# Kernel optimization log

Hardware: AMD Instinct MI355X
Metric: run time of the kernel (lower is better)

The kernel has to match this reference:

```python
"""Hybrid bidirectional encoder layer (Hymba-style parallel head groups) applied to two request batches with shared weights.

Inputs : x_prompt (BATCH, SEQ, D_MODEL), x_sample (DEC_BATCH, DEC_SEQ, D_MODEL), plus all layer weights.
Outputs: (y_prompt (BATCH, SEQ, D_MODEL), y_sample (DEC_BATCH, DEC_SEQ, D_MODEL)).

Per layer: h = RMSNorm(x); one combined input projection whose columns are split into
  [S5 input u | MLA query latent | MLA kv latent | MLA shared rotary key];
  head group A: bidirectional S5 diagonal complex SSM (groups of 16 channels, 64-dim state each) + GLU;
  head group B: multi-head latent attention with decoupled rotary key, dense bidirectional;
  each group output RMS-normalised, concatenated, one output projection, residual add;
  then RMSNorm -> gated MLP with centred depthwise conv (width 3) -> residual add.
Final RMSNorm.
"""
import math
import jax
import jax.numpy as jnp
from jax import lax


D_MODEL = 4096
BATCH = 2
SEQ = 8192
DEPTH = 1
DEC_BATCH = 2
DEC_SEQ = 4096

MIX_WIDTH = D_MODEL
SSM_WIDTH = MIX_WIDTH // 2
SSM_GROUP = 16
SSM_GROUPS = SSM_WIDTH // SSM_GROUP
SSM_STATE = 64
ATTN_WIDTH = MIX_WIDTH - SSM_WIDTH
V_HEAD_DIM = 128
N_HEADS = ATTN_WIDTH // V_HEAD_DIM
QK_NOPE_DIM = 128
QK_ROPE_DIM = 64
Q_LORA_RANK = 896
KV_LORA_RANK = 512
IN_COLS = SSM_WIDTH + Q_LORA_RANK + KV_LORA_RANK + QK_ROPE_DIM
D_FF = 11008
CONV_WIDTH = 3
Q_BLOCK = 128
ROPE_THETA = 10000.0
EPS = 1e-6


def rms_norm(x, g):
    xf = x.astype(jnp.float32)
    xf = xf * lax.rsqrt(jnp.mean(xf * xf, axis=-1, keepdims=True) + EPS)
    return (xf * g.astype(jnp.float32)).astype(x.dtype)


def rope_tables(length):
    inv = 1.0 / (ROPE_THETA ** (jnp.arange(0, QK_ROPE_DIM, 2, dtype=jnp.float32) / QK_ROPE_DIM))
    ang = jnp.arange(length, dtype=jnp.float32)[:, None] * inv[None, :]
    return jnp.cos(ang)[:, None, :], jnp.sin(ang)[:, None, :]


def apply_rope(x, cos, sin):
    xf = x.astype(jnp.float32)
    half = QK_ROPE_DIM // 2
    x1, x2 = xf[..., :half], xf[..., half:]
    return jnp.concatenate([x1 * cos - x2 * sin, x2 * cos + x1 * sin], axis=-1).astype(x.dtype)


def _ssm_combine(earlier, later):
    a_i, b_i = earlier
    a_j, b_j = later
    return a_j * a_i, a_j * b_i + b_j


def s5_mixer(u, a_re, a_im, b_re, b_im, c_re, c_im, log_dt, d_skip, glu_w):
    bsz, length, _ = u.shape
    uf = u.astype(jnp.float32).reshape(bsz, length, SSM_GROUPS, SSM_GROUP)
    lam = lax.complex(a_re.astype(jnp.float32), a_im.astype(jnp.float32))
    dt = jnp.exp(log_dt.astype(jnp.float32))[..., None]
    abar = jnp.exp(lam * dt)
    bmat = lax.complex(b_re.astype(jnp.float32), b_im.astype(jnp.float32))
    bbar = ((abar - 1.0) / lam)[..., None] * bmat
    cmat = lax.complex(c_re.astype(jnp.float32), c_im.astype(jnp.float32))
    uc = uf.astype(jnp.complex64)
    y = d_skip.astype(jnp.float32) * uf
    for direction in range(2):
        bu = jnp.einsum('blgh,gph->blgp', uc, bbar[direction])
        a_el = jnp.broadcast_to(abar[direction], bu.shape)
        _, states = lax.associative_scan(_ssm_combine, (a_el, bu), reverse=(direction == 1), axis=1)
        y = y + jnp.real(jnp.einsum('blgp,ghp->blgh', states, cmat[direction]))
    y = y.reshape(bsz, length, SSM_WIDTH).astype(u.dtype)
    g = jax.nn.gelu(y)
    return g * jax.nn.sigmoid(g @ glu_w)


def mla_mixer(q_lat, kv_lat, k_rope_raw, q_norm_g, w_q_up, kv_norm_g, w_kv_up):
    bsz, length, _ = q_lat.shape
    q = (rms_norm(q_lat, q_norm_g) @ w_q_up).reshape(bsz, length, N_HEADS, QK_NOPE_DIM + QK_ROPE_DIM)
    kv = (rms_norm(kv_lat, kv_norm_g) @ w_kv_up).reshape(bsz, length, N_HEADS, QK_NOPE_DIM + V_HEAD_DIM)
    cos, sin = rope_tables(length)
    q_nope = q[..., :QK_NOPE_DIM]
    q_rope = apply_rope(q[..., QK_NOPE_DIM:], cos, sin)
    k_nope = kv[..., :QK_NOPE_DIM]
    v = kv[..., QK_NOPE_DIM:]
    k_rope = apply_rope(k_rope_raw[:, :, None, :], cos, sin)[:, :, 0, :]
    qb = min(Q_BLOCK, length)
    nb = length // qb
    qn_blocks = q_nope.reshape(bsz, nb, qb, N_HEADS, QK_NOPE_DIM).swapaxes(0, 1)
    qr_blocks = q_rope.reshape(bsz, nb, qb, N_HEADS, QK_ROPE_DIM).swapaxes(0, 1)
    scale = (QK_NOPE_DIM + QK_ROPE_DIM) ** -0.5

    def attend(blk):
        qn, qr = blk
        s = jnp.einsum('bqhd,bkhd->bhqk', qn, k_nope) + jnp.einsum('bqhr,bkr->bhqk', qr, k_rope)
        p = jax.nn.softmax(s.astype(jnp.float32) * scale, axis=-1).astype(v.dtype)
        return jnp.einsum('bhqk,bkhd->bqhd', p, v)

    out = lax.map(attend, (qn_blocks, qr_blocks))
    return out.swapaxes(0, 1).reshape(bsz, length, ATTN_WIDTH)


def conv_ffn(h, w_up, w_gate, conv_w, conv_b, w_down):
    up = h @ w_up
    pad = jnp.pad(up, ((0, 0), (1, 1), (0, 0)))
    up = pad[:, :-2] * conv_w[0] + pad[:, 1:-1] * conv_w[1] + pad[:, 2:] * conv_w[2] + conv_b
    return (jax.nn.silu(up) * (h @ w_gate)) @ w_down


def encode(x, w_in, norm_mix_g, ssm_a_re, ssm_a_im, ssm_b_re, ssm_b_im, ssm_c_re, ssm_c_im,
           ssm_log_dt, ssm_d, ssm_glu_w, q_norm_g, w_q_up, kv_norm_g, w_kv_up, ssm_out_norm_g,
           attn_out_norm_g, w_out, norm_ffn_g, w_ffn_up, w_ffn_gate, ffn_conv_w, ffn_conv_b,
           w_ffn_down, norm_final_g):
    o1 = SSM_WIDTH
    o2 = o1 + Q_LORA_RANK
    o3 = o2 + KV_LORA_RANK
    for l in range(DEPTH):
        h = rms_norm(x, norm_mix_g[l])
        proj = h @ w_in[l]
        ssm_out = s5_mixer(proj[..., :o1], ssm_a_re[l], ssm_a_im[l], ssm_b_re[l], ssm_b_im[l],
                           ssm_c_re[l], ssm_c_im[l], ssm_log_dt[l], ssm_d[l], ssm_glu_w[l])
        attn_out = mla_mixer(proj[..., o1:o2], proj[..., o2:o3], proj[..., o3:],
                             q_norm_g[l], w_q_up[l], kv_norm_g[l], w_kv_up[l])
        merged = jnp.concatenate([rms_norm(ssm_out, ssm_out_norm_g[l]),
                                  rms_norm(attn_out, attn_out_norm_g[l])], axis=-1)
        x = x + merged @ w_out[l]
        x = x + conv_ffn(rms_norm(x, norm_ffn_g[l]), w_ffn_up[l], w_ffn_gate[l],
                         ffn_conv_w[l], ffn_conv_b[l], w_ffn_down[l])
    return rms_norm(x, norm_final_g)


def setup_inputs(seed: int = 0) -> dict:
    key = jax.random.key(seed)
    ks = jax.random.split(key, 32)
    f32 = jnp.float32

    def nrm(k, shape, scale):
        return jax.random.normal(k, shape, f32) * scale

    def gain(k, shape):
        return 1.0 + 0.02 * jax.random.normal(k, shape, f32)

    a_re = -0.5 + 0.01 * jax.random.normal(ks[4], (DEPTH, 2, SSM_GROUPS, SSM_STATE), f32)
    a_im = math.pi * jnp.arange(SSM_STATE, dtype=f32) + 0.01 * jax.random.normal(ks[5], (DEPTH, 2, SSM_GROUPS, SSM_STATE), f32)
    log_dt = jax.random.uniform(ks[10], (DEPTH, 2, SSM_GROUPS), f32, math.log(0.001), math.log(0.1))
    return {
        'x_prompt': jax.random.normal(ks[0], (BATCH, SEQ, D_MODEL), f32),
        'x_sample': jax.random.normal(ks[1], (DEC_BATCH, DEC_SEQ, D_MODEL), f32),
        'w_in': nrm(ks[2], (DEPTH, D_MODEL, IN_COLS), D_MODEL ** -0.5),
        'norm_mix_g': gain(ks[3], (DEPTH, D_MODEL)),
        'ssm_a_re': a_re,
        'ssm_a_im': a_im,
        'ssm_b_re': nrm(ks[6], (DEPTH, 2, SSM_GROUPS, SSM_STATE, SSM_GROUP), (2 * SSM_GROUP) ** -0.5),
        'ssm_b_im': nrm(ks[7], (DEPTH, 2, SSM_GROUPS, SSM_STATE, SSM_GROUP), (2 * SSM_GROUP) ** -0.5),
        'ssm_c_re': nrm(ks[8], (DEPTH, 2, SSM_GROUPS, SSM_GROUP, SSM_STATE), (2 * SSM_STATE) ** -0.5),
        'ssm_c_im': nrm(ks[9], (DEPTH, 2, SSM_GROUPS, SSM_GROUP, SSM_STATE), (2 * SSM_STATE) ** -0.5),
        'ssm_log_dt': log_dt,
        'ssm_d': nrm(ks[11], (DEPTH, SSM_GROUPS, SSM_GROUP), 1.0),
        'ssm_glu_w': nrm(ks[12], (DEPTH, SSM_WIDTH, SSM_WIDTH), SSM_WIDTH ** -0.5),
        'q_norm_g': gain(ks[13], (DEPTH, Q_LORA_RANK)),
        'w_q_up': nrm(ks[14], (DEPTH, Q_LORA_RANK, N_HEADS * (QK_NOPE_DIM + QK_ROPE_DIM)), Q_LORA_RANK ** -0.5),
        'kv_norm_g': gain(ks[15], (DEPTH, KV_LORA_RANK)),
        'w_kv_up': nrm(ks[16], (DEPTH, KV_LORA_RANK, N_HEADS * (QK_NOPE_DIM + V_HEAD_DIM)), KV_LORA_RANK ** -0.5),
        'ssm_out_norm_g': gain(ks[17], (DEPTH, SSM_WIDTH)),
        'attn_out_norm_g': gain(ks[18], (DEPTH, ATTN_WIDTH)),
        'w_out': nrm(ks[19], (DEPTH, MIX_WIDTH, D_MODEL), MIX_WIDTH ** -0.5),
        'norm_ffn_g': gain(ks[20], (DEPTH, D_MODEL)),
        'w_ffn_up': nrm(ks[21], (DEPTH, D_MODEL, D_FF), D_MODEL ** -0.5),
        'w_ffn_gate': nrm(ks[22], (DEPTH, D_MODEL, D_FF), D_MODEL ** -0.5),
        'ffn_conv_w': nrm(ks[23], (DEPTH, CONV_WIDTH, D_FF), CONV_WIDTH ** -0.5),
        'ffn_conv_b': nrm(ks[24], (DEPTH, D_FF), 0.02),
        'w_ffn_down': nrm(ks[25], (DEPTH, D_FF, D_MODEL), D_FF ** -0.5),
        'norm_final_g': gain(ks[26], (D_MODEL,)),
    }


def reference(x_prompt, x_sample, w_in, norm_mix_g, ssm_a_re, ssm_a_im, ssm_b_re, ssm_b_im,
              ssm_c_re, ssm_c_im, ssm_log_dt, ssm_d, ssm_glu_w, q_norm_g, w_q_up, kv_norm_g,
              w_kv_up, ssm_out_norm_g, attn_out_norm_g, w_out, norm_ffn_g, w_ffn_up, w_ffn_gate,
              ffn_conv_w, ffn_conv_b, w_ffn_down, norm_final_g):
    y_prompt = encode(x_prompt, w_in, norm_mix_g, ssm_a_re, ssm_a_im, ssm_b_re, ssm_b_im, ssm_c_re,
                      ssm_c_im, ssm_log_dt, ssm_d, ssm_glu_w, q_norm_g, w_q_up, kv_norm_g, w_kv_up,
                      ssm_out_norm_g, attn_out_norm_g, w_out, norm_ffn_g, w_ffn_up, w_ffn_gate,
                      ffn_conv_w, ffn_conv_b, w_ffn_down, norm_final_g)
    y_sample = encode(x_sample, w_in, norm_mix_g, ssm_a_re, ssm_a_im, ssm_b_re, ssm_b_im, ssm_c_re,
                      ssm_c_im, ssm_log_dt, ssm_d, ssm_glu_w, q_norm_g, w_q_up, kv_norm_g, w_kv_up,
                      ssm_out_norm_g, attn_out_norm_g, w_out, norm_ffn_g, w_ffn_up, w_ffn_gate,
                      ffn_conv_w, ffn_conv_b, w_ffn_down, norm_final_g)
    return (y_prompt, y_sample)
```

## Files before the change

kernel.hip:

```cpp
#include <hip/hip_runtime.h>
#include <hip/hip_bf16.h>
#include <cstdio>
#include <cstdint>

namespace pg8 {
#define PG8_LAS __attribute__((address_space(3)))
typedef unsigned short bf16_t;
typedef short bf16x8 __attribute__((ext_vector_type(8)));
typedef float f32x4 __attribute__((ext_vector_type(4)));
typedef float f32x2 __attribute__((ext_vector_type(2)));
typedef unsigned u32x4 __attribute__((ext_vector_type(4)));
typedef unsigned u32x2 __attribute__((ext_vector_type(2)));
constexpr int BM = 256, BK = 64, HALF = 128, HTB = HALF * BK * 2  , STAGE_BYTES = 8 * HTB, NXCD = 8, WGM = 8;

__host__ __device__ __forceinline__ int lds_byte(int r, int c) { const int st = (r >> 4) * 2 + (c >> 5), rr = r & 15, cc = c & 31, ob = rr * 64 + cc * 2; return st * 1024 + (ob ^ (((ob >> 9) & 1) << 5)); }
__host__ __device__ __forceinline__ void stage_rc(int b, int& R, int& C) { const int st = b / 1024, sb = b % 1024, swz = sb ^ (((sb >> 9) & 1) << 5); R = (st >> 1) * 16 + swz / 64; C = (st & 1) * 32 + (swz % 64) / 2; }
__host__ __device__ __forceinline__ int perm32(int rho) { const int n = rho >> 4, i = rho & 15; return 8 * (i >> 2) + 4 * n + (i & 3); }

struct Unit { int pm, pn; };
struct Gemm { const bf16_t* A; const bf16_t* Bt; int lda, ldb, K; };

struct StaticOrder {
    int nM, nN, nwg, G, c;
    __host__ __device__ void init(int M, int N, int G_, int c_) { nM = M / BM; nN = N / BM; nwg = nM * nN; G = G_; c = c_; }
    __host__ __device__ bool next(int i, Unit& u) const {
        const long L = (long)i * G + c; if (L >= nwg) return false;
        int wgid = (int)L; { const int q = nwg / NXCD, r = nwg % NXCD, xcd = wgid % NXCD, off = wgid / NXCD; wgid = (xcd < r ? xcd * (q + 1) : r * (q + 1) + (xcd - r) * q) + off; }
        const int nig = WGM * nN, gid = wgid / nig, fm = gid * WGM, gsz = (nM - fm) < WGM ? (nM - fm) : WGM;
        u.pm = fm + ((wgid % nig) % gsz); u.pn = (wgid % nig) / gsz; return true;
    }
};
struct ZeroOrder { int n, G, c; __host__ __device__ bool next(int i, Unit& u) const { const long L = (long)i * G + c; if (L >= n) return false; u.pm = 0; u.pn = 0; return true; } };
struct GroupOrder {
    int n, per, G, c;
    __host__ __device__ bool next(int i, Unit& u) const { const long L = (long)i * G + c; if (L >= n) return false; u.pm = (int)L; u.pn = (int)L / per; return true; }
};

__device__ __forceinline__ unsigned cvt_pk_bf16(float lo, float hi) { unsigned r; asm volatile("v_cvt_pk_bf16_f32 %0, %1, %2" : "=v"(r) : "v"(lo), "v"(hi)); return r; }
__device__ __forceinline__ u32x4 pack8(const f32x4 a, const f32x4 b) { u32x4 w; w.x = cvt_pk_bf16(a[0], a[1]); w.y = cvt_pk_bf16(a[2], a[3]); w.z = cvt_pk_bf16(b[0], b[1]); w.w = cvt_pk_bf16(b[2], b[3]); return w; }

template <class Epi, class Sched>
__device__ __forceinline__ void gemm_phase(PG8_LAS unsigned char* lds, const Gemm g, const Sched& S, const Epi& E) {
    int tid_l = threadIdx.x; asm volatile("" : "+v"(tid_l));
    const int tid = tid_l, wid = __builtin_amdgcn_readfirstlane(tid >> 6), lane = tid & 63, wr = wid >> 2, wc = wid & 3, fr = lane & 15, fq = lane >> 4;
    const int K = g.K, nt = K / BK;
    unsigned voffA[2], voffB[2];
#pragma unroll
    for (int i = 0; i < 2; ++i) { int R, C; stage_rc(tid * 16 + i * 8192, R, C); const int Rb = Epi::PERM ? ((R & ~31) + perm32(R & 31)) : R;
        voffA[i] = (unsigned)(R * g.lda + C) * 2u; voffB[i] = (unsigned)(Rb * g.ldb + C) * 2u; }
    asm volatile("" : "+v"(voffA[0]), "+v"(voffA[1]), "+v"(voffB[0]), "+v"(voffB[1]));
    const size_t kstep = (size_t)(BK * 2);
    const size_t hstepA = (size_t)HALF * g.lda * 2, hstepB = (size_t)HALF * g.ldb * 2;
    const size_t tstepA = 2 * hstepA, tstepB = 2 * hstepB;
    const unsigned ldsw = (unsigned)wid * 1024u;
    const int aoff = lds_byte(wr * 64 + fr, fq * 8), boff = lds_byte(wc * 32 + fr, fq * 8);
#define PG8_SA(b, h) (((b) * 2 + (h)) * HTB)
#define PG8_SB(b, h) ((4 + (b) * 2 + (h)) * HTB)
#define PG8_STAGE(bufoff, gbase, voff) do { _Pragma("unroll") for (int _i = 0; _i < 2; ++_i) \
        __builtin_amdgcn_global_load_lds((const unsigned*)((const char*)(gbase) + (voff)[_i]), (PG8_LAS unsigned*)(lds + (bufoff) + ldsw + _i * 8192), 16, 0, 0); } while (0)
#define PG8_LDA(dst, b, h) do { _Pragma("unroll") for (int m = 0; m < 4; ++m) _Pragma("unroll") for (int k = 0; k < 2; ++k) dst[m][k] = *(const PG8_LAS bf16x8*)(lds + PG8_SA(b, h) + aoff + m * 2048 + k * 1024); } while (0)
#define PG8_LDB(dst, b, h) do { _Pragma("unroll") for (int n = 0; n < 2; ++n) _Pragma("unroll") for (int k = 0; k < 2; ++k) dst[n][k] = *(const PG8_LAS bf16x8*)(lds + PG8_SB(b, h) + boff + n * 2048 + k * 1024); } while (0)
#define PG8_MMA(ai, bj, At, Bt) do { __builtin_amdgcn_s_setprio(1); _Pragma("unroll") for (int m = 0; m < 4; ++m) _Pragma("unroll") for (int n = 0; n < 2; ++n) _Pragma("unroll") for (int k = 0; k < 2; ++k) \
        acc[ai][bj][m][n] = __builtin_amdgcn_mfma_f32_16x16x32_bf16(Bt[n][k], At[m][k], acc[ai][bj][m][n], 0, 0, 0); __builtin_amdgcn_s_setprio(0); } while (0)
#define PG8_WAIT_V(n) asm volatile("s_waitcnt vmcnt(" #n ")" ::: "memory")
#define PG8_WAIT_L(n) asm volatile("s_waitcnt lgkmcnt(" #n ")" ::: "memory")
#define PG8_BAR __builtin_amdgcn_s_barrier()
#define PG8_SCHED __builtin_amdgcn_sched_barrier(0)
    Unit cur, nxt; int ui = 0;
    if (!S.next(0, cur)) return;
    f32x4 acc[2][2][4][2];
#pragma unroll
    for (int a = 0; a < 2; ++a)
#pragma unroll
        for (int b = 0; b < 2; ++b)
#pragma unroll
            for (int m = 0; m < 4; ++m)
#pragma unroll
                for (int n = 0; n < 2; ++n) acc[a][b][m][n] = (f32x4){0.f, 0.f, 0.f, 0.f};
    bf16x8 At[4][2], B0[2][2], B1[2][2];
    const char* cA = (const char*)g.A + (size_t)cur.pm * tstepA; const char* cB = (const char*)g.Bt + (size_t)cur.pn * tstepB;
    PG8_STAGE(PG8_SB(0, 0), cB, voffB); PG8_STAGE(PG8_SB(0, 1), cB + hstepB, voffB); PG8_STAGE(PG8_SA(0, 0), cA, voffA); PG8_STAGE(PG8_SA(0, 1), cA + hstepA, voffA);
    if (wr == 1) PG8_BAR;
    PG8_WAIT_V(2); PG8_BAR;
    PG8_STAGE(PG8_SB(1, 0), cB + kstep, voffB); PG8_STAGE(PG8_SA(1, 0), cA + kstep, voffA); PG8_STAGE(PG8_SB(1, 1), cB + hstepB + kstep, voffB);
    PG8_WAIT_V(6); PG8_BAR;
    for (;;) {
        const bool has_next = S.next(ui + 1, nxt);
        const char* nA = has_next ? (const char*)g.A + (size_t)nxt.pm * tstepA : cA; const char* nB = has_next ? (const char*)g.Bt + (size_t)nxt.pn * tstepB : cB;
#pragma unroll 1
        for (int t = 0; t < nt; t += 2) {
            const bool last = (t == nt - 2);
            if constexpr (Epi::MIDK) { if (t == (nt >> 1)) E.midk(acc, cur, wr, fr); }
            const char* a1 = cA + (size_t)(t + 1) * kstep;
            const char* a2 = last ? nA : cA + (size_t)(t + 2) * kstep; const char* b2 = last ? nB : cB + (size_t)(t + 2) * kstep;
            const char* a3 = a2 + kstep; const char* b3 = b2 + kstep;
            PG8_LDB(B0, 0, 0); PG8_LDB(B1, 0, 1); PG8_SCHED; PG8_LDA(At, 0, 0); PG8_STAGE(PG8_SA(1, 1), a1 + hstepA, voffA);
            PG8_WAIT_V(8); PG8_WAIT_L(0); PG8_BAR; PG8_MMA(0, 0, At, B0); PG8_MMA(0, 1, At, B1); PG8_BAR; PG8_SCHED;
            PG8_LDA(At, 0, 1); PG8_STAGE(PG8_SB(0, 0), b2, voffB); PG8_STAGE(PG8_SB(0, 1), b2 + hstepB, voffB); PG8_STAGE(PG8_SA(0, 0), a2, voffA);
            PG8_WAIT_V(8); PG8_WAIT_L(0); PG8_BAR; PG8_MMA(1, 0, At, B0); PG8_MMA(1, 1, At, B1); PG8_BAR; PG8_SCHED;
            PG8_LDB(B0, 1, 0); PG8_LDB(B1, 1, 1); PG8_SCHED; PG8_LDA(At, 1, 0); PG8_STAGE(PG8_SA(0, 1), a2 + hstepA, voffA);
            PG8_WAIT_V(8); PG8_WAIT_L(0); PG8_BAR; PG8_MMA(0, 0, At, B0); PG8_MMA(0, 1, At, B1); PG8_BAR; PG8_SCHED;
            PG8_LDA(At, 1, 1); PG8_STAGE(PG8_SB(1, 0), b3, voffB); PG8_STAGE(PG8_SB(1, 1), b3 + hstepB, voffB); PG8_STAGE(PG8_SA(1, 0), a3, voffA);
            PG8_WAIT_V(8); PG8_WAIT_L(0); PG8_BAR; PG8_MMA(1, 0, At, B0); PG8_MMA(1, 1, At, B1); PG8_BAR; PG8_SCHED;
        }
        if (wr == 0) PG8_BAR;
        E(acc, cur, wr, wc, fr, fq);
        if (!has_next) break;
#pragma unroll
        for (int a = 0; a < 2; ++a)
#pragma unroll
            for (int b = 0; b < 2; ++b)
#pragma unroll
                for (int m = 0; m < 4; ++m)
#pragma unroll
                    for (int n = 0; n < 2; ++n) acc[a][b][m][n] = (f32x4){0.f, 0.f, 0.f, 0.f};
        cur = nxt; cA = nA; cB = nB; ++ui;
        if (wr == 1) PG8_BAR;
    }
    PG8_WAIT_V(0);
    PG8_BAR;
#undef PG8_SA
#undef PG8_SB
#undef PG8_STAGE
#undef PG8_LDA
#undef PG8_LDB
#undef PG8_MMA
#undef PG8_WAIT_V
#undef PG8_WAIT_L
#undef PG8_BAR
#undef PG8_SCHED
}
}

constexpr int T = 24576, DM = 4096, DFF = 11008;
constexpr int NCHUNK = T / 16;
constexpr int QLAT = 896, KVLAT = 512, QW = 3072, KVW = 4096, MIXW = 2048;
constexpr float EPS = 1e-6f;
__device__ __forceinline__ int pos_of(int r) { return r < 16384 ? (r & 8191) : (r & 4095); }
__device__ __forceinline__ int len_of(int r) { return r < 16384 ? 8192 : 4096; }

typedef unsigned short bf16;
#define GAS __attribute__((address_space(1)))
#define LAS __attribute__((address_space(3)))
typedef unsigned v4u __attribute__((ext_vector_type(4)));
typedef unsigned v2u __attribute__((ext_vector_type(2)));
typedef float f32x4 __attribute__((ext_vector_type(4)));
typedef float f32x2 __attribute__((ext_vector_type(2)));
typedef short bf16x8 __attribute__((ext_vector_type(8)));

__device__ __forceinline__ unsigned f2bf(float f) { unsigned u = __builtin_bit_cast(unsigned, f); return (u + 0x7fffu + ((u >> 16) & 1u)) >> 16; }
__device__ __forceinline__ unsigned pk2(float lo, float hi) { return f2bf(lo) | (f2bf(hi) << 16); }
__device__ __forceinline__ float bf2f(unsigned short b) { return __builtin_bit_cast(float, (unsigned)b << 16); }
__device__ __forceinline__ float bflo(unsigned w) { return __builtin_bit_cast(float, w << 16); }
__device__ __forceinline__ float bfhi(unsigned w) { return __builtin_bit_cast(float, w & 0xffff0000u); }
__device__ __forceinline__ float sigmoidf_fast(float x) { return __builtin_amdgcn_rcpf(1.0f + __builtin_amdgcn_exp2f(-1.4426950408889634f * x)); }
__device__ __forceinline__ float gelu_tanh(float y) { const float in = 1.5957691216057308f * (y + 0.044715f * y * y * y); return y * sigmoidf_fast(in); }

namespace pg8 {
#define EPI_ROWS const int row0 = u.pm * 256 + wr * 64 + fr
__device__ __forceinline__ float sq8(const f32x4 a, const f32x4 b) { return (a[0] * a[0] + a[1] * a[1]) + (a[2] * a[2] + a[3] * a[3]) + (b[0] * b[0] + b[1] * b[1]) + (b[2] * b[2] + b[3] * b[3]); }
__device__ __forceinline__ float red_fq(float s) { s += __shfl_xor(s, 16); s += __shfl_xor(s, 32); return s; }

__device__ __forceinline__ f32x4 rope4(const f32x4 v, const f32x4 cs) { f32x4 o; o[0] = v[0] * cs[0] - v[1] * cs[1]; o[1] = v[1] * cs[0] + v[0] * cs[1]; o[2] = v[2] * cs[2] - v[3] * cs[3]; o[3] = v[3] * cs[2] + v[2] * cs[3]; return o; }

#define LAUNDER(p) asm volatile("" : "+v"(p))
struct EpiNull { static constexpr bool PERM = true, MIDK = false;
    __device__ __forceinline__ void midk(f32x4 (&)[2][2][4][2], const Unit&, int, int) const {}
    __device__ __forceinline__ void operator()(const f32x4 (&acc)[2][2][4][2], const Unit& u, int wr, int wc, int fr, int fq) const {
#pragma unroll
        for (int ai = 0; ai < 2; ++ai)
#pragma unroll
            for (int bj = 0; bj < 2; ++bj)
                asm volatile("" :: "v"(acc[ai][bj][0][0]), "v"(acc[ai][bj][0][1]), "v"(acc[ai][bj][1][0]), "v"(acc[ai][bj][1][1]), "v"(acc[ai][bj][2][0]), "v"(acc[ai][bj][2][1]), "v"(acc[ai][bj][3][0]), "v"(acc[ai][bj][3][1]));
    } };
struct EpiWin {
    static constexpr bool PERM = true, MIDK = false;
    const float* rstd_x; bf16_t* X; bf16_t* qlat; bf16_t* kvlat; bf16_t* krope; float* stQ; float* stKV; const float* ropetab;
    __device__ __forceinline__ void midk(f32x4 (&)[2][2][4][2], const Unit&, int, int) const {}
    __device__ __forceinline__ void operator()(const f32x4 (&acc)[2][2][4][2], const Unit& u, int wr, int wc, int fr, int fq) const {
        EPI_ROWS; const int tile = u.pn;
        const GAS float* rsp = (const GAS float*)(rstd_x + row0); LAUNDER(rsp);
        if (tile < 8) {
            const int c0 = tile * 256 + wc * 32 + 8 * fq;
            GAS bf16_t* xp0 = (GAS bf16_t*)X + ((size_t)((c0 >> 4) * NCHUNK + (row0 >> 4)) * 512 + 256 + (row0 & 15) * 16 + (c0 & 15)); LAUNDER(xp0);
#pragma unroll
            for (int ai = 0; ai < 2; ++ai)
#pragma unroll
                for (int m = 0; m < 4; ++m) { const float rs = rsp[ai * 128 + m * 16];
#pragma unroll
                    for (int bj = 0; bj < 2; ++bj)
                        *(GAS u32x4*)(xp0 + ((size_t)(bj * 8) * NCHUNK + ai * 8 + m) * 512) = pack8(acc[ai][bj][m][0] * rs, acc[ai][bj][m][1] * rs); }
        } else if (tile < 14) {
            const bool isq = tile < 12; const int tl = isq ? tile - 8 : tile - 12; const int ld = isq ? QLAT : KVLAT;
            const int c0 = tl * 256 + wc * 32 + 8 * fq;
            GAS bf16_t* op = (GAS bf16_t*)(isq ? qlat : kvlat) + (size_t)row0 * ld + c0; GAS float* sp = (GAS float*)(isq ? stQ + (size_t)row0 * 16 : stKV + (size_t)row0 * 8) + tl * 4 + wc; LAUNDER(op); LAUNDER(sp);
#pragma unroll
            for (int ai = 0; ai < 2; ++ai)
#pragma unroll
                for (int m = 0; m < 4; ++m) { const float rs = rsp[ai * 128 + m * 16]; float ss = 0.f;
#pragma unroll
                    for (int bj = 0; bj < 2; ++bj) { const f32x4 v0 = acc[ai][bj][m][0] * rs, v1 = acc[ai][bj][m][1] * rs; ss += sq8(v0, v1);
                        if (c0 + bj * 128 < ld) *(GAS u32x4*)(op + (size_t)(ai * 128 + m * 16) * ld + bj * 128) = pack8(v0, v1); }
                    ss = red_fq(ss); if (fq == 0) sp[(size_t)(ai * 128 + m * 16) * (isq ? 16 : 8)] = ss; }
        } else {
            if (wc < 2) { const int c = wc * 32 + 8 * fq;
                GAS bf16_t* op = (GAS bf16_t*)krope + (size_t)row0 * 64 + c; LAUNDER(op);
#pragma unroll
                for (int ai = 0; ai < 2; ++ai)
#pragma unroll
                    for (int m = 0; m < 4; ++m) { const int row = row0 + ai * 128 + m * 16; const float rs = rsp[ai * 128 + m * 16]; const int pos = pos_of(row);
                        const f32x4 cs0 = *(const GAS f32x4*)((const GAS float*)ropetab + (size_t)pos * 64 + c), cs1 = *(const GAS f32x4*)((const GAS float*)ropetab + (size_t)pos * 64 + c + 4);
                        const f32x4 v0 = rope4(acc[ai][0][m][0] * rs, cs0), v1 = rope4(acc[ai][0][m][1] * rs, cs1);
                        *(GAS u32x4*)(op + (size_t)(ai * 128 + m * 16) * 64) = pack8(v0, v1); } }
        }
    }
};
struct EpiSsm1 {
    static constexpr bool PERM = true, MIDK = false;
    bf16_t* X;
    __device__ __forceinline__ void midk(f32x4 (&)[2][2][4][2], const Unit&, int, int) const {}
    __device__ __forceinline__ void operator()(const f32x4 (&acc)[2][2][4][2], const Unit& u, int wr, int wc, int fr, int fq) const {
        EPI_ROWS; GAS bf16_t* op = (GAS bf16_t*)X + (size_t)row0 * 512 + wc * 32 + 8 * fq; LAUNDER(op);
#pragma unroll
        for (int ai = 0; ai < 2; ++ai)
#pragma unroll
            for (int m = 0; m < 4; ++m)
#pragma unroll
                for (int bj = 0; bj < 2; ++bj) *(GAS u32x4*)(op + (size_t)(ai * 128 + m * 16) * 512 + bj * 128) = pack8(acc[ai][bj][m][0], acc[ai][bj][m][1]);
    }
};
struct EpiSsm2 {
    static constexpr bool PERM = true, MIDK = false;
    bf16_t* gact;
    __device__ __forceinline__ void midk(f32x4 (&)[2][2][4][2], const Unit&, int, int) const {}
    __device__ __forceinline__ void operator()(const f32x4 (&acc)[2][2][4][2], const Unit& u, int wr, int wc, int fr, int fq) const {
        EPI_ROWS; const int g = u.pn; const int c0 = wc * 32 + 8 * fq;
        GAS bf16_t* op = (GAS bf16_t*)gact + ((size_t)(row0 - g * NCHUNK) * 16 + (c0 >> 4)) * MIXW + g * 16 + (c0 & 15); LAUNDER(op);
#pragma unroll
        for (int ai = 0; ai < 2; ++ai)
#pragma unroll
            for (int m = 0; m < 4; ++m)
#pragma unroll
                for (int bj = 0; bj < 2; ++bj) { f32x4 v0 = acc[ai][bj][m][0], v1 = acc[ai][bj][m][1];
#pragma unroll
                    for (int e = 0; e < 4; ++e) { v0[e] = gelu_tanh(v0[e]); v1[e] = gelu_tanh(v1[e]); }
                    *(GAS u32x4*)(op + ((size_t)(ai * 128 + m * 16) * 16 + bj * 8) * MIXW) = pack8(v0, v1); }
    }
};
struct EpiQ {
    static constexpr bool PERM = true, MIDK = false;
    const float* rstd_q; bf16_t* q; const float* ropetab;
    __device__ __forceinline__ void midk(f32x4 (&)[2][2][4][2], const Unit&, int, int) const {}
    __device__ __forceinline__ void operator()(const f32x4 (&acc)[2][2][4][2], const Unit& u, int wr, int wc, int fr, int fq) const {
        EPI_ROWS; const GAS float* rsp = (const GAS float*)(rstd_q + row0); GAS bf16_t* op = (GAS bf16_t*)q + (size_t)row0 * QW + u.pn * 256 + wc * 32 + 8 * fq; LAUNDER(rsp); LAUNDER(op);
#pragma unroll
        for (int ai = 0; ai < 2; ++ai)
#pragma unroll
            for (int m = 0; m < 4; ++m) { const int row = row0 + ai * 128 + m * 16; const float rs = rsp[ai * 128 + m * 16]; const int pos = pos_of(row);
#pragma unroll
                for (int bj = 0; bj < 2; ++bj) { const int strip = 8 * u.pn + 4 * bj + wc, s6 = strip % 6;
                    f32x4 v0 = acc[ai][bj][m][0] * rs, v1 = acc[ai][bj][m][1] * rs;
                    if (s6 >= 4) { const int pc = (s6 - 4) * 32 + 8 * fq;
                        const f32x4 cs0 = *(const GAS f32x4*)((const GAS float*)ropetab + (size_t)pos * 64 + pc), cs1 = *(const GAS f32x4*)((const GAS float*)ropetab + (size_t)pos * 64 + pc + 4);
                        v0 = rope4(v0, cs0); v1 = rope4(v1, cs1); }
                    *(GAS u32x4*)(op + (size_t)(ai * 128 + m * 16) * QW + bj * 128) = pack8(v0, v1); } }
    }
};
struct EpiKV {
    static constexpr bool PERM = true, MIDK = false;
    const float* rstd_kv; bf16_t* kv;
    __device__ __forceinline__ void midk(f32x4 (&)[2][2][4][2], const Unit&, int, int) const {}
    __device__ __forceinline__ void operator()(const f32x4 (&acc)[2][2][4][2], const Unit& u, int wr, int wc, int fr, int fq) const {
        EPI_ROWS; const GAS float* rsp = (const GAS float*)(rstd_kv + row0); GAS bf16_t* op = (GAS bf16_t*)kv + (size_t)row0 * KVW + u.pn * 256 + wc * 32 + 8 * fq; LAUNDER(rsp); LAUNDER(op);
#pragma unroll
        for (int ai = 0; ai < 2; ++ai)
#pragma unroll
            for (int m = 0; m < 4; ++m) { const float rs = rsp[ai * 128 + m * 16];
#pragma unroll
                for (int bj = 0; bj < 2; ++bj) *(GAS u32x4*)(op + (size_t)(ai * 128 + m * 16) * KVW + bj * 128) = pack8(acc[ai][bj][m][0] * rs, acc[ai][bj][m][1] * rs); }
    }
};
struct EpiGlu {
    static constexpr bool PERM = true, MIDK = false;
    const bf16_t* gact; bf16_t* merged; float* stA;
    __device__ __forceinline__ void midk(f32x4 (&)[2][2][4][2], const Unit&, int, int) const {}
    __device__ __forceinline__ void operator()(const f32x4 (&acc)[2][2][4][2], const Unit& u, int wr, int wc, int fr, int fq) const {
        EPI_ROWS; const int c0 = u.pn * 256 + wc * 32 + 8 * fq;
        const GAS bf16_t* gp = (const GAS bf16_t*)gact + (size_t)row0 * MIXW + c0; GAS bf16_t* op = (GAS bf16_t*)merged + (size_t)row0 * DM + c0; GAS float* sp = (GAS float*)stA + (size_t)row0 * 32 + u.pn * 4 + wc; LAUNDER(gp); LAUNDER(op); LAUNDER(sp);
#pragma unroll
        for (int ai = 0; ai < 2; ++ai)
#pragma unroll
            for (int m = 0; m < 4; ++m) { float ss = 0.f;
#pragma unroll
                for (int bj = 0; bj < 2; ++bj) {
                    const u32x4 gw = *(const GAS u32x4*)(gp + (size_t)(ai * 128 + m * 16) * MIXW + bj * 128);
                    f32x4 v0, v1; const f32x4 a0 = acc[ai][bj][m][0], a1 = acc[ai][bj][m][1];
                    v0[0] = bflo(gw.x) * sigmoidf_fast(a0[0]); v0[1] = bfhi(gw.x) * sigmoidf_fast(a0[1]); v0[2] = bflo(gw.y) * sigmoidf_fast(a0[2]); v0[3] = bfhi(gw.y) * sigmoidf_fast(a0[3]);
                    v1[0] = bflo(gw.z) * sigmoidf_fast(a1[0]); v1[1] = bfhi(gw.z) * sigmoidf_fast(a1[1]); v1[2] = bflo(gw.w) * sigmoidf_fast(a1[2]); v1[3] = bfhi(gw.w) * sigmoidf_fast(a1[3]);
                    ss += sq8(v0, v1);
                    *(GAS u32x4*)(op + (size_t)(ai * 128 + m * 16) * DM + bj * 128) = pack8(v0, v1); }
                ss = red_fq(ss); if (fq == 0) sp[(size_t)(ai * 128 + m * 16) * 32] = ss; }
    }
};
struct EpiWout {
    static constexpr bool PERM = true, MIDK = true;
    const float* xp; const float* xs; const float* r2; const float* ratio; float* xres; bf16_t* x1b; float* stA;
    __device__ __forceinline__ void midk(f32x4 (&acc)[2][2][4][2], const Unit& u, int wr, int fr) const {
        EPI_ROWS; const GAS float* rp = (const GAS float*)(ratio + row0); LAUNDER(rp);
#pragma unroll
        for (int ai = 0; ai < 2; ++ai)
#pragma unroll
            for (int m = 0; m < 4; ++m) { const float rt = rp[ai * 128 + m * 16];
#pragma unroll
                for (int bj = 0; bj < 2; ++bj)
#pragma unroll
                    for (int n = 0; n < 2; ++n) acc[ai][bj][m][n] *= rt; }
    }
    __device__ __forceinline__ void operator()(const f32x4 (&acc)[2][2][4][2], const Unit& u, int wr, int wc, int fr, int fq) const {
        EPI_ROWS; const int c0 = u.pn * 256 + wc * 32 + 8 * fq; const int rowt = u.pm * 256;
        const GAS float* xin = (const GAS float*)(rowt < 16384 ? xp + (size_t)row0 * DM : xs + (size_t)(row0 - 16384) * DM) + c0;
        const GAS float* rsp = (const GAS float*)(r2 + row0); GAS float* xo = (GAS float*)xres + (size_t)row0 * DM + c0; GAS bf16_t* bo = (GAS bf16_t*)x1b + (size_t)row0 * DM + c0; GAS float* sp = (GAS float*)stA + (size_t)row0 * 64 + u.pn * 4 + wc;
        LAUNDER(xin); LAUNDER(rsp); LAUNDER(xo); LAUNDER(bo); LAUNDER(sp);
#pragma unroll
        for (int ai = 0; ai < 2; ++ai)
#pragma unroll
            for (int m = 0; m < 4; ++m) { const float rs = rsp[ai * 128 + m * 16]; float ss = 0.f; const size_t ro = (size_t)(ai * 128 + m * 16) * DM;
#pragma unroll
                for (int bj = 0; bj < 2; ++bj) {
                    const f32x4 v0 = *(const GAS f32x4*)(xin + ro + bj * 128) + acc[ai][bj][m][0] * rs, v1 = *(const GAS f32x4*)(xin + ro + bj * 128 + 4) + acc[ai][bj][m][1] * rs;
                    ss += sq8(v0, v1);
                    *(GAS f32x4*)(xo + ro + bj * 128) = v0; *(GAS f32x4*)(xo + ro + bj * 128 + 4) = v1;
                    *(GAS u32x4*)(bo + ro + bj * 128) = pack8(v0, v1); }
                ss = red_fq(ss); if (fq == 0) sp[(size_t)(ai * 128 + m * 16) * 64] = ss; }
    }
};
__device__ __forceinline__ float dpp_ror1(float v) { return __builtin_bit_cast(float, __builtin_amdgcn_update_dpp(0, __builtin_bit_cast(int, v), 0x121, 0xf, 0xf, false)); }
__device__ __forceinline__ float dpp_rol1(float v) { return __builtin_bit_cast(float, __builtin_amdgcn_update_dpp(0, __builtin_bit_cast(int, v), 0x12f, 0xf, 0xf, false)); }
struct EpiFfnA {
    static constexpr bool PERM = true, MIDK = false;
    const float* rstd; int row_base; bf16_t* act; bf16_t* halo_up; bf16_t* halo_gate; const float* cw; const float* cb;
    __device__ __forceinline__ void midk(f32x4 (&)[2][2][4][2], const Unit&, int, int) const {}
    __device__ __forceinline__ void operator()(const f32x4 (&acc)[2][2][4][2], const Unit& u, int wr, int wc, int fr, int fq) const {
        EPI_ROWS; const int f0 = u.pn * 128 + wc * 32 + 8 * fq;
        const GAS float* rsp = (const GAS float*)(rstd + row_base + row0); GAS bf16_t* actp = (GAS bf16_t*)act + (size_t)row0 * DFF + f0;
        const int strip0 = u.pm * 4 + wr;
        GAS bf16_t* hup_p = (GAS bf16_t*)halo_up + (size_t)strip0 * 4 * DFF + f0; GAS bf16_t* hg_p = (GAS bf16_t*)halo_gate + (size_t)strip0 * 2 * DFF + f0;
        const GAS float* cwp = (const GAS float*)(cw + f0); const GAS float* cbp = (const GAS float*)(cb + f0);
        asm volatile("" : "+v"(rsp), "+v"(actp), "+v"(hup_p), "+v"(hg_p), "+v"(cwp), "+v"(cbp));
#pragma unroll
        for (int ai = 0; ai < 2; ++ai) {
            float rs[4];
#pragma unroll
            for (int m = 0; m < 4; ++m) rs[m] = rsp[ai * 128 + m * 16];
#pragma unroll
            for (int n = 0; n < 2; ++n) {
                const f32x4 w0 = *(const GAS f32x4*)(cwp + 4 * n), w1 = *(const GAS f32x4*)(cwp + DFF + 4 * n), w2 = *(const GAS f32x4*)(cwp + 2 * DFF + 4 * n), wb = *(const GAS f32x4*)(cbp + 4 * n);
                f32x4 res[4], Uu[4];
#pragma unroll
                for (int e = 0; e < 4; ++e) {
                    float U[4], R[4], L[4];
#pragma unroll
                    for (int m = 0; m < 4; ++m) { U[m] = acc[ai][0][m][n][e] * rs[m]; R[m] = dpp_ror1(U[m]); L[m] = dpp_rol1(U[m]); Uu[m][e] = U[m]; }
#pragma unroll
                    for (int m = 0; m < 4; ++m) {
                        const float prev = (fr == 0) ? R[m > 0 ? m - 1 : 0] : R[m];
                        const float next = (fr == 15) ? L[m < 3 ? m + 1 : 3] : L[m];
                        const float cv = w0[e] * prev + w1[e] * U[m] + w2[e] * next + wb[e];
                        res[m][e] = cv * sigmoidf_fast(cv) * (acc[ai][1][m][n][e] * rs[m]);
                    }
                }
#pragma unroll
                for (int m = 0; m < 4; ++m) {
                    const bool edge = (m == 0 && fr == 0) || (m == 3 && fr == 15);
                    if (!edge) { u32x2 w; w.x = cvt_pk_bf16(res[m][0], res[m][1]); w.y = cvt_pk_bf16(res[m][2], res[m][3]); *(GAS u32x2*)(actp + (size_t)(ai * 128 + m * 16) * DFF + 4 * n) = w; }
                    if (m == 0 || m == 3) {
                        const int hs = (m == 0) ? (fr == 0 ? 0 : (fr == 1 ? 1 : -1)) : (fr == 14 ? 2 : (fr == 15 ? 3 : -1));
                        if (hs >= 0) { u32x2 w; w.x = cvt_pk_bf16(Uu[m][0], Uu[m][1]); w.y = cvt_pk_bf16(Uu[m][2], Uu[m][3]);
                            *(GAS u32x2*)(hup_p + ((size_t)(ai * 2) * 4 + hs) * DFF + 4 * n) = w;
                            if (hs == 0 || hs == 3) { const f32x4 gv = acc[ai][1][m][n] * rs[m]; u32x2 wg; wg.x = cvt_pk_bf16(gv[0], gv[1]); wg.y = cvt_pk_bf16(gv[2], gv[3]);
                                *(GAS u32x2*)(hg_p + ((size_t)(ai * 2) * 2 + (hs == 3 ? 1 : 0)) * DFF + 4 * n) = wg; } }
                    }
                }
            }
        }
    }
};
struct EpiDown {
    static constexpr bool PERM = true, MIDK = false;
    float* xres; int row_base; float* stA;
    __device__ __forceinline__ void midk(f32x4 (&)[2][2][4][2], const Unit&, int, int) const {}
    __device__ __forceinline__ void operator()(const f32x4 (&acc)[2][2][4][2], const Unit& u, int wr, int wc, int fr, int fq) const {
        EPI_ROWS; GAS float* xo = (GAS float*)xres + (size_t)(row_base + row0) * DM + u.pn * 256 + wc * 32 + 8 * fq; GAS float* sp = (GAS float*)stA + (size_t)(row_base + row0) * 64 + u.pn * 4 + wc; LAUNDER(xo); LAUNDER(sp);
#pragma unroll
        for (int ai = 0; ai < 2; ++ai)
#pragma unroll
            for (int m = 0; m < 4; ++m) { float ss = 0.f; const size_t ro = (size_t)(ai * 128 + m * 16) * DM;
#pragma unroll
                for (int bj = 0; bj < 2; ++bj) { GAS float* p = xo + ro + bj * 128;
                    const f32x4 v0 = *(const f32x4*)p + acc[ai][bj][m][0], v1 = *(const GAS f32x4*)(p + 4) + acc[ai][bj][m][1];
                    ss += sq8(v0, v1); *(f32x4*)p = v0; *(GAS f32x4*)(p + 4) = v1; }
                ss = red_fq(ss); if (fq == 0) sp[(size_t)(ai * 128 + m * 16) * 64] = ss; }
    }
};
#undef EPI_ROWS
}

namespace attn {
using s16x4  = __attribute__((ext_vector_type(4))) short;
using f32x16 = __attribute__((ext_vector_type(16))) float;
using u32x4  = __attribute__((ext_vector_type(4))) unsigned;
constexpr int NW = 8, QBLK = 32, KVBLK = 64;
constexpr float SCALE = 0.07216878364870322f;
constexpr float THR = 8.f;
constexpr int LDQ = 3072, LDK = 4096, LDR = 64, LDO = 4096;
constexpr int SHM_V = KVBLK * 128 * 2, SHM_K = KVBLK * 128 * 2, SHM_R = KVBLK * 64 * 2;
constexpr int OFF_V = 0, OFF_K = 2 * SHM_V, OFF_R = OFF_K + 2 * SHM_K, OFF_WS = OFF_R + 2 * SHM_R, SHM_ATTN = OFF_WS + NW * 64 * 4;
#define KSWZ(row, colB) ((row) * 256 + ((colB) ^ (((row) & 7) << 4)))
#define RSWZ(row, ch) ((row) * 128 + ((((ch) ^ (((row) >> 1) & 7))) << 4))
#define SBAR() __builtin_amdgcn_sched_barrier(0)
__device__ __forceinline__ int crow(int r, int hi) { return (r & 3) + 8 * (r >> 2) + 4 * hi; }
__device__ __forceinline__ unsigned cvtpk(float lo, float hi) { unsigned r; asm volatile("v_cvt_pk_bf16_f32 %0, %1, %2" : "=v"(r) : "v"(lo), "v"(hi)); return r; }

__device__ __forceinline__ void partialSM(f32x16& p0, f32x16& p1, float& m_reg, float& mn, float& alpha) {
  constexpr float C = SCALE * 1.4426950408889634f;
  float pmax = p0[0];
#pragma unroll
  for (int r = 1; r < 16; ++r) pmax = fmaxf(pmax, p0[r]);
#pragma unroll
  for (int r = 0; r < 16; ++r) pmax = fmaxf(pmax, p1[r]);
  { auto rr = __builtin_amdgcn_permlane32_swap(__float_as_uint(pmax), __float_as_uint(pmax), false, false);
    pmax = fmaxf(__uint_as_float(rr[0]), __uint_as_float(rr[1])); }
  if (__builtin_expect(__all(pmax - m_reg <= THR / SCALE), 1)) { mn = m_reg; alpha = 1.f; }
  else { mn = fmaxf(m_reg, pmax); alpha = __builtin_amdgcn_exp2f((m_reg - mn) * C); m_reg = mn; }
  float mnC = -mn * C;
#pragma unroll
  for (int r = 0; r < 16; ++r) p0[r] = fmaf(p0[r], C, mnC);
#pragma unroll
  for (int r = 0; r < 16; ++r) p1[r] = fmaf(p1[r], C, mnC);
#pragma unroll
  for (int r = 0; r < 16; ++r) p0[r] = __builtin_amdgcn_exp2f(p0[r]);
}
__device__ __forceinline__ void finishSM(f32x16& p0, f32x16& p1, float alpha, float& l_reg, bf16x8& pa0, bf16x8& pa1, bf16x8& pa2, bf16x8& pa3) {
#pragma unroll
  for (int r = 0; r < 16; ++r) p1[r] = __builtin_amdgcn_exp2f(p1[r]);
  float ps = 0;
#pragma unroll
  for (int r = 0; r < 16; ++r) ps += p0[r];
#pragma unroll
  for (int r = 0; r < 16; ++r) ps += p1[r];
  { auto rr = __builtin_amdgcn_permlane32_swap(__float_as_uint(ps), __float_as_uint(ps), false, false);
    ps = __uint_as_float(rr[0]) + __uint_as_float(rr[1]); }
  l_reg = l_reg * alpha + ps;
#define PK4(P, BASE, OUT) do { unsigned a0 = cvtpk(P[BASE + 0], P[BASE + 1]), a1 = cvtpk(P[BASE + 2], P[BASE + 3]);   \
    unsigned b0 = cvtpk(P[BASE + 4], P[BASE + 5]), b1 = cvtpk(P[BASE + 6], P[BASE + 7]);                              \
    auto r0 = __builtin_amdgcn_permlane32_swap(a0, b0, false, false); auto r1 = __builtin_amdgcn_permlane32_swap(a1, b1, false, false); \
    u32x4 w = {r0[0], r1[0], r0[1], r1[1]}; OUT = *reinterpret_cast<bf16x8*>(&w); } while (0)
  PK4(p0, 0, pa0); PK4(p0, 8, pa1); PK4(p1, 0, pa2); PK4(p1, 8, pa3);
#undef PK4
}
__device__ __forceinline__ void qkt(f32x16& p0, f32x16& p1, const char* Ks, const char* Rs, const bf16x8* qr, int r32, int hi) {
  p0 = f32x16{}; p1 = f32x16{};
#pragma unroll
  for (int g4 = 0; g4 < 2; ++g4) {
#pragma unroll
    for (int dd = 0; dd < 4; ++dd) { const int d0 = g4 * 4 + dd; const int cb = (d0 * 16 + hi * 8) * 2;
      bf16x8 b0 = *reinterpret_cast<const bf16x8*>(Ks + KSWZ(r32, cb));
      bf16x8 b1 = *reinterpret_cast<const bf16x8*>(Ks + KSWZ(32 + r32, cb));
      p0 = __builtin_amdgcn_mfma_f32_32x32x16_bf16(b0, qr[d0], p0, 0, 0, 0);
      p1 = __builtin_amdgcn_mfma_f32_32x32x16_bf16(b1, qr[d0], p1, 0, 0, 0); }
    SBAR();
  }
#pragma unroll
  for (int d0 = 0; d0 < 4; ++d0) { const int ch = d0 * 2 + hi;
    bf16x8 b0 = *reinterpret_cast<const bf16x8*>(Rs + RSWZ(r32, ch));
    bf16x8 b1 = *reinterpret_cast<const bf16x8*>(Rs + RSWZ(32 + r32, ch));
    p0 = __builtin_amdgcn_mfma_f32_32x32x16_bf16(b0, qr[8 + d0], p0, 0, 0, 0);
    p1 = __builtin_amdgcn_mfma_f32_32x32x16_bf16(b1, qr[8 + d0], p1, 0, 0, 0); }
}
__device__ __forceinline__ int v_st(int k, int c) { const int kk = (k & ~0xC) | ((k & 4) << 1) | ((k & 8) >> 1); return ((kk >> 3) * 4 + (c >> 5)) * 512 + ((kk & 7) * 32 + (c & 31)) * 2; }
__device__ __forceinline__ int v_rd_base(int lane) { return ((lane & 3) << 3) | (((lane >> 2) & 3) << 6) | (((lane >> 4) & 1) << 5) | (((lane >> 5) & 1) << 8); }
constexpr int v_rd_off(int d0, int ks, int half) { return d0 * 512 + ks * 4096 + half * 2048; }
template <int OFF> __device__ __forceinline__ s16x4 tr_read(int vb) {
  s16x4 r; asm volatile("ds_read_b64_tr_b16 %0, %1 offset:%2" : "=&v"(r) : "v"(vb), "i"(OFF) : "memory"); return r;
}
template <int D0> __device__ __forceinline__ void pv_one(f32x16& od, int vb, bf16x8 pa0, bf16x8 pa1, bf16x8 pa2, bf16x8 pa3) {
  const s16x4 l0 = tr_read<v_rd_off(D0, 0, 0)>(vb), h0 = tr_read<v_rd_off(D0, 0, 1)>(vb), l1 = tr_read<v_rd_off(D0, 1, 0)>(vb), h1 = tr_read<v_rd_off(D0, 1, 1)>(vb);
  const s16x4 l2 = tr_read<v_rd_off(D0, 2, 0)>(vb), h2 = tr_read<v_rd_off(D0, 2, 1)>(vb), l3 = tr_read<v_rd_off(D0, 3, 0)>(vb), h3 = tr_read<v_rd_off(D0, 3, 1)>(vb);
  asm volatile("s_waitcnt lgkmcnt(0)" ::: "memory"); SBAR();
#define PK(L, H) (bf16x8){L[0], L[1], L[2], L[3], H[0], H[1], H[2], H[3]}
  od = __builtin_amdgcn_mfma_f32_32x32x16_bf16(pa0, PK(l0, h0), od, 0, 0, 0);
  od = __builtin_amdgcn_mfma_f32_32x32x16_bf16(pa1, PK(l1, h1), od, 0, 0, 0);
  od = __builtin_amdgcn_mfma_f32_32x32x16_bf16(pa2, PK(l2, h2), od, 0, 0, 0);
  od = __builtin_amdgcn_mfma_f32_32x32x16_bf16(pa3, PK(l3, h3), od, 0, 0, 0);
#undef PK
}
__device__ __forceinline__ void pv_d0(f32x16* o, int vb, bf16x8 pa0, bf16x8 pa1, bf16x8 pa2, bf16x8 pa3) {
  pv_one<0>(o[0], vb, pa0, pa1, pa2, pa3); pv_one<1>(o[1], vb, pa0, pa1, pa2, pa3); pv_one<2>(o[2], vb, pa0, pa1, pa2, pa3); pv_one<3>(o[3], vb, pa0, pa1, pa2, pa3);
}

__device__ __forceinline__ void attn_unit(const bf16* __restrict__ Qb, const bf16* __restrict__ Kh, const bf16* __restrict__ Vh, const bf16* __restrict__ Rh,
                                          bf16* __restrict__ Ob, float* __restrict__ st, int seq, char* lds) {
  int tid_l = threadIdx.x; asm volatile("" : "+v"(tid_l));
  const int tid = tid_l, wid = tid >> 6, lane = tid & 63, r32 = lane & 31, hi = lane >> 5;
  char* V_lds = lds + OFF_V; char* K_lds = lds + OFF_K; char* R_lds = lds + OFF_R;
  float* ws = (float*)(lds + OFF_WS) + wid * 64; float* li_l = ws; float* al_l = ws + 32;
  float m_reg = -1e30f, l_reg = 0; f32x16 o[4] = {}; bf16x8 qr[12];
  const bf16* Qw = Qb + (long)(wid * QBLK + r32) * LDQ + hi * 8;
#pragma unroll
  for (int d0 = 0; d0 < 12; ++d0) qr[d0] = *reinterpret_cast<const bf16x8*>(Qw + d0 * 16);
  const int sr = tid >> 4, sc = (tid & 15) * 8, vst0 = v_st(sr, sc), vst1 = v_st(32 + sr, sc);
  const int rr_ = tid >> 3, rch = tid & 7, rst = RSWZ(rr_, rch);
  const int vb0 = (int)(uintptr_t)V_lds + v_rd_base(lane);
  struct { bf16x8 vs0, vs1, ks0, ks1, rs0; } sr_[1];
#define SLOAD(i, k0) do { sr_[i].vs0 = *reinterpret_cast<const bf16x8*>(&Vh[(long)((k0) + sr) * LDK + sc]); sr_[i].vs1 = *reinterpret_cast<const bf16x8*>(&Vh[(long)((k0) + 32 + sr) * LDK + sc]); \
    sr_[i].ks0 = *reinterpret_cast<const bf16x8*>(&Kh[(long)((k0) + sr) * LDK + sc]); sr_[i].ks1 = *reinterpret_cast<const bf16x8*>(&Kh[(long)((k0) + 32 + sr) * LDK + sc]); \
    sr_[i].rs0 = *reinterpret_cast<const bf16x8*>(&Rh[(long)((k0) + rr_) * LDR + rch * 8]); } while (0)
#define SWRITE(b, i) do { *(bf16x8*)(V_lds + (b) * SHM_V + vst0) = sr_[i].vs0;          \
    *(bf16x8*)(V_lds + (b) * SHM_V + vst1) = sr_[i].vs1; int kc = sc * 2;               \
    *(bf16x8*)(K_lds + (b) * SHM_K + KSWZ(sr, kc)) = sr_[i].ks0;                       \
    *(bf16x8*)(K_lds + (b) * SHM_K + KSWZ(32 + sr, kc)) = sr_[i].ks1;                  \
    *(bf16x8*)(R_lds + (b) * SHM_R + rst) = sr_[i].rs0; } while (0)
#define SWAIT() asm volatile("s_waitcnt vmcnt(0)" ::: "memory")
#define RESC(a) do { if (__any((a) < 1.f)) { if (hi == 0) al_l[r32] = (a); asm volatile("s_waitcnt lgkmcnt(0)" ::: "memory"); \
    _Pragma("unroll") for (int d = 0; d < 4; ++d) _Pragma("unroll") for (int r = 0; r < 16; ++r) o[d][r] *= al_l[crow(r, hi)]; } } while (0)
  f32x16 p0, p1; float mn, al; bf16x8 pa0, pa1, pa2, pa3; const int NT = seq / KVBLK;
  SLOAD(0, 0); asm volatile("s_waitcnt vmcnt(0)" ::: "memory"); SWRITE(0, 0); __syncthreads();
#pragma unroll 1
  for (int j = 0; j < NT; ++j) {
    const int b = j & 1;
    if (j + 1 < NT) SLOAD(0, (j + 1) * KVBLK);
    SBAR(); qkt(p0, p1, K_lds + b * SHM_K, R_lds + b * SHM_R, qr, r32, hi);
    partialSM(p0, p1, m_reg, mn, al);
    RESC(al);
    finishSM(p0, p1, al, l_reg, pa0, pa1, pa2, pa3); SBAR();
    pv_d0(o, vb0 + b * SHM_V, pa0, pa1, pa2, pa3);
    if (j + 1 < NT) { SWRITE(b ^ 1, 0); }
    __syncthreads();
  }
  if (hi == 0) li_l[r32] = l_reg; asm volatile("s_waitcnt lgkmcnt(0)" ::: "memory");
  GAS bf16* Ow = (GAS bf16*)Ob + (long)(wid * QBLK + 4 * hi) * LDO + r32; GAS float* stw = (GAS float*)st + (long)(wid * QBLK + 4 * hi) * 16;
  asm volatile("" : "+v"(Ow), "+v"(stw));
#pragma unroll
  for (int r = 0; r < 16; ++r) { const int ro = (r & 3) + 8 * (r >> 2); const float rl = __builtin_amdgcn_rcpf(li_l[ro + 4 * hi]); float ss = 0.f;
#pragma unroll
    for (int d0 = 0; d0 < 4; ++d0) { const float v = o[d0][r] * rl; ss += v * v; Ow[(long)ro * LDO + d0 * 32] = (bf16)f2bf(v); }
    ss += __shfl_xor(ss, 1); ss += __shfl_xor(ss, 2); ss += __shfl_xor(ss, 4); ss += __shfl_xor(ss, 8); ss += __shfl_xor(ss, 16);
    if (r32 == 0) stw[ro * 16] = ss; }
#undef SLOAD
#undef SWRITE
#undef SWAIT
#undef RESC
}
#undef KSWZ
#undef RSWZ
#undef SBAR
}

constexpr size_t MiB = 1u << 20;
constexpr size_t WS_CTL = 0, CTL_ZERO_BYTES = 1 * MiB;
constexpr size_t WS_RSTDX = 1 * MiB, WS_RSTDQ = WS_RSTDX + 98304, WS_RSTDKV = WS_RSTDQ + 98304, WS_R2 = WS_RSTDKV + 98304, WS_RATIO = WS_R2 + 98304, WS_RSTDX1 = WS_RATIO + 98304;
constexpr size_t WS_STA = 2 * MiB;
constexpr size_t WS_STB = 8 * MiB;
constexpr size_t WS_STQ = 10 * MiB;
constexpr size_t WS_STKV = 12 * MiB;
constexpr size_t WS_ROPE = 13 * MiB;
constexpr size_t WS_WIN = 16 * MiB;
constexpr size_t WS_WGLU = 46 * MiB;
constexpr size_t WS_WQ = 54 * MiB;
constexpr size_t WS_WKV = 60 * MiB;
constexpr size_t WS_WOUT = 64 * MiB;
constexpr size_t WS_WUG = 96 * MiB;
constexpr size_t WS_WDN = 268 * MiB;
constexpr size_t WS_W1T = 354 * MiB;
constexpr size_t WS_W2T = 370 * MiB;
constexpr size_t WS_A = 402 * MiB;
constexpr size_t WS_B = 594 * MiB;
constexpr size_t WS_QLAT = 786 * MiB, WS_KVLAT = 828 * MiB, WS_KROPE = 852 * MiB;
constexpr size_t WS_GACT = 856 * MiB;
constexpr size_t WS_HUP = 952 * MiB, WS_HGATE = 964 * MiB, WS_END = 970 * MiB;
static_assert(WS_HUP + (size_t)128 * 4 * DFF * 2 <= WS_HGATE && WS_HGATE + (size_t)128 * 2 * DFF * 2 <= WS_END, "halo");
constexpr size_t OUT_X = 0, OUT_KV = 192 * MiB;
constexpr int CW_BAR = 4096;

constexpr int NWAVES = 8;
constexpr int RING_BYTES = 131072, LDSCTL_OFF = RING_BYTES, MISC_OFF = LDSCTL_OFF + 320, LDS_BYTES = 147456;

typedef GAS unsigned gu32;
#define RLX_AGENT __ATOMIC_RELAXED, __HIP_MEMORY_SCOPE_AGENT
#define LDS_WAIT() asm volatile("s_waitcnt lgkmcnt(0)" ::: "memory")

#define XB_TMO      128
#define XB_XCNT(j)  (256  + 64 * (j))
#define XB_XSUB(j)  (1280 + 64 * (j))
#define XB_XGEN(j)  (2304 + 64 * (j))
#define XB_TOP      3328
#define XB_TOPGEN   3392
#define XCD_BAR_WORDS 3456
#define XB_SPIN_CAP (1u << 18)
__device__ __forceinline__ unsigned xb_ld(unsigned* p)              { return __hip_atomic_load(p, __ATOMIC_RELAXED, __HIP_MEMORY_SCOPE_AGENT); }
__device__ __forceinline__ unsigned xb_add(unsigned* p, unsigned v) { return __hip_atomic_fetch_add(p, v, __ATOMIC_RELAXED, __HIP_MEMORY_SCOPE_AGENT); }
__device__ __forceinline__ unsigned xb_xcc_id() { return (unsigned)__builtin_amdgcn_s_getreg((3 << 11) | 20) & 0xFu; }
#define XB_SPIN(cond, bar) do { unsigned _sp = 0; while (cond) { __builtin_amdgcn_s_sleep(1); \
    if ((++_sp & 255u) == 0u) { if (xb_ld(&(bar)[XB_TMO])) break; if (_sp > XB_SPIN_CAP) { atomicAdd(&(bar)[XB_TMO], 1u); break; } } } } while (0)
struct XcdBarrier { unsigned* bar; unsigned x; volatile LAS unsigned* st; };
__device__ __forceinline__ XcdBarrier xcd_barrier_post(unsigned* bar, volatile LAS unsigned* st) {
    XcdBarrier b; b.bar = bar; b.x = xb_xcc_id(); b.st = st;
    if (threadIdx.x == 0) (void)xb_add(&bar[XB_XCNT(b.x)], 1u);
    return b;
}
__device__ __forceinline__ void xcd_barrier_complete(unsigned* bar, unsigned x, unsigned& nloc, unsigned& nx) {
    const unsigned G = gridDim.x * gridDim.y * gridDim.z;
    unsigned sum, cnt, mine, sp = 0u;
    for (;;) {
        sum = 0u; cnt = 0u; mine = 0u;
#pragma unroll
        for (unsigned j = 0; j < 16; ++j) { const unsigned c = xb_ld(&bar[XB_XCNT(j)]); sum += c; cnt += (c > 0u) ? 1u : 0u; mine = (j == x) ? c : mine; }
        if (sum == G) break;
        __builtin_amdgcn_s_sleep(1);
        if ((++sp & 255u) == 0u) { if (xb_ld(&bar[XB_TMO])) break; if (sp > XB_SPIN_CAP) { atomicAdd(&bar[XB_TMO], 1u); break; } }
    }
    nloc = mine > 0u ? mine : 1u; nx = cnt > 0u ? cnt : 1u;
}
__device__ __forceinline__ void xcd_barrier(const XcdBarrier& b) {
    asm volatile("s_waitcnt vmcnt(0)" ::: "memory");
    __syncthreads();
    if (threadIdx.x == 0) {
        unsigned* bar = b.bar;
        __builtin_amdgcn_s_waitcnt(0);
        unsigned nloc = b.st[0], nx = b.st[1];
        if (nloc == 0u) { xcd_barrier_complete(bar, b.x, nloc, nx); b.st[0] = nloc; b.st[1] = nx; }
        const unsigned old = xb_add(&bar[XB_XSUB(b.x)], 1u);
        const unsigned gen = old / nloc;
        if (old + 1u == (gen + 1u) * nloc) {
            __builtin_amdgcn_fence(__ATOMIC_RELEASE, "agent");
            asm volatile("s_waitcnt vmcnt(0)" ::: "memory");
            const unsigned og = xb_add(&bar[XB_TOP], 1u);
            const unsigned tg = og / nx;
            if (og + 1u == (tg + 1u) * nx) xb_add(&bar[XB_TOPGEN], 1u);
            else XB_SPIN(xb_ld(&bar[XB_TOPGEN]) == tg, bar);
            __builtin_amdgcn_fence(__ATOMIC_ACQUIRE, "agent");
            xb_add(&bar[XB_XGEN(b.x)], 1u);
            asm volatile("s_waitcnt vmcnt(0)" ::: "memory");
        } else {
            XB_SPIN(xb_ld(&bar[XB_XGEN(b.x)]) == gen, bar);
            __builtin_amdgcn_fence(__ATOMIC_ACQUIRE, "agent");
            asm volatile("s_waitcnt vmcnt(0)" ::: "memory");
        }
    }
    __syncthreads();
}

__device__ __forceinline__ float wave_sum(float v) {
#pragma unroll
    for (int o = 1; o < 64; o <<= 1) v += __shfl_xor(v, o);
    return v;
}
template <class RowMap>
__device__ __forceinline__ void transpose_item(const float* W, int K, int N, bf16* WT, const float* g1, const float* g2, int ksplit, RowMap rm, LAS float* scr, int item, int lane) {
    const int nblk = N / 32, kb = item / nblk, nb = item % nblk, k0 = 64 * kb, n0 = 32 * nb;
    float wv[32];
    const GAS float* wp = (const GAS float*)W + (size_t)(k0 + (lane >> 5)) * N + n0 + (lane & 31);
#pragma unroll
    for (int i = 0; i < 32; ++i) wv[i] = wp[(size_t)(2 * i) * N];
#pragma unroll
    for (int i = 0; i < 32; ++i) { const int kk = 2 * i + (lane >> 5), k = k0 + kk; const float gn = g1 ? (k < ksplit ? g1[k] : g2[k - ksplit]) : 1.0f;
        scr[kk * 33 + (lane & 31)] = wv[i] * gn; }
    LDS_WAIT(); asm volatile("" ::: "memory");
    const int c = lane & 7;
#pragma unroll
    for (int j = 0; j < 4; ++j) { const int n = (lane >> 3) + 8 * j; const LAS float* s = scr + (8 * c) * 33 + n;
        v4u o; o.x = pg8::cvt_pk_bf16(s[0 * 33], s[1 * 33]); o.y = pg8::cvt_pk_bf16(s[2 * 33], s[3 * 33]); o.z = pg8::cvt_pk_bf16(s[4 * 33], s[5 * 33]); o.w = pg8::cvt_pk_bf16(s[6 * 33], s[7 * 33]);
        *(GAS v4u*)(WT + (size_t)rm(n0 + n) * K + k0 + 8 * c) = o; }
    LDS_WAIT(); asm volatile("" ::: "memory");
}
struct RmId  { __device__ __forceinline__ int operator()(int n) const { return n; } };
struct RmWin { __device__ __forceinline__ int operator()(int n) const { if (n < 2944) return n; if (n < 3456) return n + 128; const int i = n - 3456; return 3584 + (i < 32 ? 2 * i : 2 * (i - 32) + 1); } };
struct RmQ   { __device__ __forceinline__ int operator()(int n) const { const int r = n % 192, hb = n - r; if (r < 128) return n; const int i = r - 128; return hb + 128 + (i < 32 ? 2 * i : 2 * (i - 32) + 1); } };
struct RmUp  { __device__ __forceinline__ int operator()(int n) const { return (n >> 7) * 256 + (n & 127); } };
struct RmGate{ __device__ __forceinline__ int operator()(int n) const { return (n >> 7) * 256 + 128 + (n & 127); } };

__device__ __forceinline__ void sincos_d(double a, double& s, double& c) {
    const double kd = __builtin_rint(a * 0.63661977236758134308); const long k = (long)kd;
    double r = __builtin_fma(-kd, 1.57079632679489655800e+00, a); r = __builtin_fma(-kd, 6.12323399573676603587e-17, r);
    const double r2 = r * r;
    double sp = 1.0 / 6227020800.0; sp = sp * r2 - 1.0 / 39916800.0; sp = sp * r2 + 1.0 / 362880.0; sp = sp * r2 - 1.0 / 5040.0; sp = sp * r2 + 1.0 / 120.0; sp = sp * r2 - 1.0 / 6.0; sp = sp * r2 * r + r;
    double cp = 1.0 / 479001600.0; cp = cp * r2 - 1.0 / 3628800.0; cp = cp * r2 + 1.0 / 40320.0; cp = cp * r2 - 1.0 / 720.0; cp = cp * r2 + 1.0 / 24.0; cp = cp * r2 - 0.5; cp = cp * r2 + 1.0;
    const int q = (int)(k & 3);
    s = (q == 0) ? sp : (q == 1) ? cp : (q == 2) ? -sp : -cp;
    c = (q == 0) ? cp : (q == 1) ? -sp : (q == 2) ? -cp : sp;
}

__device__ __forceinline__ void ssm_weights_group(int g, const float* a_re, const float* a_im, const float* b_re, const float* b_im, const float* c_re, const float* c_im,
                                                  const float* log_dt, const float* dskip, bf16* W1t, bf16* W2t, LAS float* L, int tid) {
    LAS float* PW = L;
    LAS float* BB = PW + 2 * 17 * 64 * 2;
    LAS float* CC = BB + 2 * 64 * 16 * 2;
    LAS float* KT = CC + 2 * 16 * 64 * 2;
    for (int i = tid; i < 2 * 17 * 64; i += 512) { const int d = i / (17 * 64), e = (i / 64) % 17, p = i & 63;
        const double dt = exp((double)log_dt[d * 128 + g]); const double are = a_re[(d * 128 + g) * 64 + p], aim = a_im[(d * 128 + g) * 64 + p];
        const double mag = exp((double)e * dt * are); double s, c; sincos_d((double)e * dt * aim, s, c);
        PW[i * 2] = (float)(mag * c); PW[i * 2 + 1] = (float)(mag * s); }
    for (int i = tid; i < 2 * 64 * 16; i += 512) { const int d = i / 1024, p = (i >> 4) & 63, h = i & 15;
        const double dt = exp((double)log_dt[d * 128 + g]); const double are = a_re[(d * 128 + g) * 64 + p], aim = a_im[(d * 128 + g) * 64 + p];
        const double x = dt * are, y = dt * aim; double sy, cy, sh, ch; sincos_d(y, sy, cy); sincos_d(0.5 * y, sh, ch);
        const double em1 = expm1(x); const double re1 = em1 * cy - 2.0 * sh * sh, im1 = (em1 + 1.0) * sy;
        const double den = are * are + aim * aim; const double qre = (re1 * are + im1 * aim) / den, qim = (im1 * are - re1 * aim) / den;
        const size_t bi = ((size_t)((d * 128 + g) * 64 + p)) * 16 + h; const double br = b_re[bi], bim = b_im[bi];
        BB[i * 2] = (float)(qre * br - qim * bim); BB[i * 2 + 1] = (float)(qre * bim + qim * br); }
    for (int i = tid; i < 2 * 16 * 64; i += 512) { const int d = i / 1024, h = (i >> 6) & 15, p = i & 63; const size_t ci = ((size_t)((d * 128 + g) * 16 + h)) * 64 + p;
        CC[i * 2] = c_re[ci]; CC[i * 2 + 1] = c_im[ci]; }
    __syncthreads();
    { const int d = tid >> 8, e = (tid >> 4) & 15, h = tid & 15; float acc[16];
#pragma unroll
        for (int q = 0; q < 16; ++q) acc[q] = 0.f;
        for (int p = 0; p < 64; ++p) { const float cr = CC[((d * 16 + h) * 64 + p) * 2], ci = CC[((d * 16 + h) * 64 + p) * 2 + 1];
            const float pr = PW[((d * 17 + e) * 64 + p) * 2], pi = PW[((d * 17 + e) * 64 + p) * 2 + 1];
            const float tr = cr * pr - ci * pi, ti = cr * pi + ci * pr; const LAS f32x4* bp = (const LAS f32x4*)(BB + ((d * 64 + p) * 16) * 2);
#pragma unroll
            for (int q = 0; q < 8; ++q) { const f32x4 b = bp[q]; acc[2 * q] += tr * b[0] - ti * b[1]; acc[2 * q + 1] += tr * b[2] - ti * b[3]; } }
#pragma unroll
        for (int q = 0; q < 16; ++q) KT[((d * 16 + e) * 16 + h) * 16 + q] = acc[q]; }
    __syncthreads();
    for (int i = tid; i < 256 * 32; i += 512) { const int n = i >> 5, k0 = (i & 31) * 8; const int d = n >> 7, im = (n >> 6) & 1, p = n & 63; const int s = k0 >> 4, h0 = k0 & 15, e = d ? s : 15 - s;
        const float pr = PW[((d * 17 + e) * 64 + p) * 2], pi = PW[((d * 17 + e) * 64 + p) * 2 + 1]; float v[8];
#pragma unroll
        for (int j = 0; j < 8; ++j) { const float br = BB[((d * 64 + p) * 16 + h0 + j) * 2], bi = BB[((d * 64 + p) * 16 + h0 + j) * 2 + 1]; v[j] = im ? (pr * bi + pi * br) : (pr * br - pi * bi); }
        v4u o; o.x = pk2(v[0], v[1]); o.y = pk2(v[2], v[3]); o.z = pk2(v[4], v[5]); o.w = pk2(v[6], v[7]);
        *(GAS v4u*)(W1t + ((size_t)(g * 256 + n)) * 256 + k0) = o; }
    for (int i = tid; i < 256 * 64; i += 512) { const int n = i >> 6, k0 = (i & 63) * 8; const int j = n >> 4, h = n & 15; float v[8];
        if (k0 < 256) { const int d = k0 >> 7, im = (k0 >> 6) & 1, p0 = k0 & 63, e = d ? 16 - j : j + 1;
#pragma unroll
            for (int q = 0; q < 8; ++q) { const int p = p0 + q; const float cr = CC[((d * 16 + h) * 64 + p) * 2], ci = CC[((d * 16 + h) * 64 + p) * 2 + 1];
                const float pr = PW[((d * 17 + e) * 64 + p) * 2], pi = PW[((d * 17 + e) * 64 + p) * 2 + 1]; v[q] = im ? -(cr * pi + ci * pr) : (cr * pr - ci * pi); }
        } else { const int s = (k0 - 256) >> 4, h0 = (k0 - 256) & 15;
#pragma unroll
            for (int q = 0; q < 8; ++q) { const int hh = h0 + q; float val = 0.f;
                if (s <= j) val += KT[((0 * 16 + (j - s)) * 16 + h) * 16 + hh];
                if (s >= j) val += KT[((1 * 16 + (s - j)) * 16 + h) * 16 + hh];
                if (s == j && h == hh) val += dskip[g * 16 + h];
                v[q] = val; } }
        v4u o; o.x = pk2(v[0], v[1]); o.y = pk2(v[2], v[3]); o.z = pk2(v[4], v[5]); o.w = pk2(v[6], v[7]);
        *(GAS v4u*)(W2t + ((size_t)(g * 256 + n)) * 512 + k0) = o; }
    __syncthreads();
}
#ifndef PROBE_ATTN
#define PROBE_ATTN 1
#endif
#ifndef PROBE_P0
#define PROBE_P0 1
#endif
#ifndef PROBE_P1
#define PROBE_P1 1
#endif
#ifndef PROBE_P7
#define PROBE_P7 1
#endif
#ifndef PROBE_FA
#define PROBE_FA 1
#endif

struct Args { const float* in[27]; float* out; unsigned char* ws; int ph_lo, ph_hi; };

__global__ void __launch_bounds__(NWAVES * 64, 2) enc_fwd(Args args) {
    extern __shared__ __attribute__((aligned(16))) unsigned char lds[];
    LAS unsigned char* ldsb = (LAS unsigned char*)lds;
    volatile LAS unsigned* MISC = (volatile LAS unsigned*)(ldsb + MISC_OFF);
    const int tid = threadIdx.x, lane = tid & 63, wave = __builtin_amdgcn_readfirstlane(tid >> 6);
    const int G = gridDim.x, bx = blockIdx.x; const int vcu = (G % 8 == 0) ? (bx % 8) * (G / 8) + bx / 8 : bx;
    const int gw = vcu * NWAVES + wave, NGW = G * NWAVES, gt = vcu * (NWAVES * 64) + tid, NGT = G * NWAVES * 64;
    unsigned char* ws = args.ws; unsigned char* outb = (unsigned char*)args.out;
    gu32* ctl = (gu32*)(ws + WS_CTL);
    const float* x_p = args.in[0]; const float* x_s = args.in[1];
    float* rstd_x = (float*)(ws + WS_RSTDX); float* rstd_q = (float*)(ws + WS_RSTDQ); float* rstd_kv = (float*)(ws + WS_RSTDKV);
    float* r2v = (float*)(ws + WS_R2); float* ratio = (float*)(ws + WS_RATIO); float* rstd_x1 = (float*)(ws + WS_RSTDX1);
    float* stA = (float*)(ws + WS_STA); float* stB = (float*)(ws + WS_STB); float* stQ = (float*)(ws + WS_STQ); float* stKV = (float*)(ws + WS_STKV);
    float* ropetab = (float*)(ws + WS_ROPE);
    bf16* Wi = (bf16*)(ws + WS_WIN); bf16* Wglu = (bf16*)(ws + WS_WGLU); bf16* Wq = (bf16*)(ws + WS_WQ); bf16* Wkv = (bf16*)(ws + WS_WKV); bf16* Wout = (bf16*)(ws + WS_WOUT);
    bf16* Wug = (bf16*)(ws + WS_WUG); bf16* Wdn = (bf16*)(ws + WS_WDN); bf16* W1t = (bf16*)(ws + WS_W1T); bf16* W2t = (bf16*)(ws + WS_W2T);
    bf16* bufA = (bf16*)(ws + WS_A); bf16* bufB = (bf16*)(ws + WS_B);
    bf16* qlat = (bf16*)(ws + WS_QLAT); bf16* kvlat = (bf16*)(ws + WS_KVLAT); bf16* krope = (bf16*)(ws + WS_KROPE); bf16* gact = (bf16*)(ws + WS_GACT);
    bf16* hup = (bf16*)(ws + WS_HUP); bf16* hgate = (bf16*)(ws + WS_HGATE);
    bf16* X = (bf16*)(outb + OUT_X); bf16* kvb = (bf16*)(outb + OUT_KV);

    for (int u = tid; u < (LDS_BYTES - LDSCTL_OFF) / 4; u += NWAVES * 64) ((LAS unsigned*)(ldsb + LDSCTL_OFF))[u] = 0u;
    __syncthreads();
    XcdBarrier bar = xcd_barrier_post((unsigned*)(ctl + CW_BAR), MISC + 8);
    const int lo = args.ph_lo, hi = args.ph_hi;
#ifndef PHMASK
#define PHMASK 0xfffffffu
#endif
#define IN(k) (((PHMASK >> ((k) < 9 ? (k) : ((k) >= 18 ? 12 : 9 + ((k) - 9) % 3))) & 1u) && lo <= (k) && (k) < hi)
#define SEAM(k) do { if (IN(k) && IN((k) + 1)) xcd_barrier(bar); } while (0)

#pragma unroll 1
    for (int rep = 0; rep < PROBE_P0; ++rep)
    if (IN(0)) {
        if (rep) __syncthreads();
        if (vcu < 128) ssm_weights_group(vcu, args.in[4], args.in[5], args.in[6], args.in[7], args.in[8], args.in[9], args.in[10], args.in[11], W1t, W2t, (LAS float*)ldsb, tid);
        LAS float* scr = (LAS float*)(ldsb + wave * 16384);
        constexpr int I_IN = 64 * 110, I_GLU = 32 * 64, I_Q = 14 * 96, I_KV = 8 * 128, I_OUT = 64 * 128, I_UP = 64 * 344, I_DN = 172 * 128;
        constexpr int NITEMS = I_IN + I_GLU + I_Q + I_KV + I_OUT + 2 * I_UP + I_DN;
        for (int it = gw; it < NITEMS; it += NGW) {
            int r = it;
            if (r < I_IN) { transpose_item(args.in[2], 4096, 3520, Wi, args.in[3], args.in[3], 4096, RmWin(), scr, r, lane); continue; } r -= I_IN;
            if (r < I_GLU) { transpose_item(args.in[12], 2048, 2048, Wglu, nullptr, nullptr, 0, RmId(), scr, r, lane); continue; } r -= I_GLU;
            if (r < I_Q) { transpose_item(args.in[14], 896, 3072, Wq, args.in[13], args.in[13], 896, RmQ(), scr, r, lane); continue; } r -= I_Q;
            if (r < I_KV) { transpose_item(args.in[16], 512, 4096, Wkv, args.in[15], args.in[15], 512, RmId(), scr, r, lane); continue; } r -= I_KV;
            if (r < I_OUT) { transpose_item(args.in[19], 4096, 4096, Wout, args.in[17], args.in[18], 2048, RmId(), scr, r, lane); continue; } r -= I_OUT;
            if (r < I_UP) { transpose_item(args.in[21], 4096, 11008, Wug, args.in[20], args.in[20], 4096, RmUp(), scr, r, lane); continue; } r -= I_UP;
            if (r < I_UP) { transpose_item(args.in[22], 4096, 11008, Wug, args.in[20], args.in[20], 4096, RmGate(), scr, r, lane); continue; } r -= I_UP;
            transpose_item(args.in[25], 11008, 4096, Wdn, nullptr, nullptr, 0, RmId(), scr, r, lane);
        }
        for (int i = gt; i < 320 * 512; i += NGT) { const int rr = i >> 9, c8 = (i & 511) * 8; const int row = rr < 128 ? 2944 + rr : 3648 + (rr - 128);
            *(GAS v4u*)(Wi + (size_t)row * 4096 + c8) = (v4u){0u, 0u, 0u, 0u}; }
        for (int m = gw; m < T; m += NGW) { const float* xr = m < 16384 ? x_p + (size_t)m * DM : x_s + (size_t)(m - 16384) * DM;
            f32x4 v[16]; float s = 0.f;
#pragma unroll
            for (int j = 0; j < 16; ++j) { v[j] = *((const GAS f32x4*)xr + lane + 64 * j); s += (v[j].x * v[j].x + v[j].y * v[j].y) + (v[j].z * v[j].z + v[j].w * v[j].w); }
            s = wave_sum(s); if (lane == 0) rstd_x[m] = 1.0f / sqrtf(s * (1.0f / DM) + EPS);
            GAS v2u* o8 = (GAS v2u*)(bufA + (size_t)m * DM) + lane;
#pragma unroll
            for (int j = 0; j < 16; ++j) o8[64 * j] = (v2u){pg8::cvt_pk_bf16(v[j].x, v[j].y), pg8::cvt_pk_bf16(v[j].z, v[j].w)}; }
        for (int i = gt; i < 8192 * 32; i += NGT) { const int pos = i >> 5, k = i & 31; const double inv = exp(-(double)k * (9.210340371976184 / 32.0));
            double s, c; sincos_d((double)pos * inv, s, c); *(GAS f32x2*)(ropetab + (size_t)i * 2) = (f32x2){(float)c, (float)s}; }
    }
    SEAM(0);

#pragma unroll 1
    for (int rep = 0; rep < PROBE_P1; ++rep)
    if (IN(1)) {
        pg8::Gemm g{bufA, Wi, DM, DM, DM}; pg8::StaticOrder S; S.init(T, 3840, G, bx);
        pg8::EpiWin E{rstd_x, X, qlat, kvlat, krope, stQ, stKV, ropetab};
        pg8::gemm_phase(ldsb, g, S, E);
    }
    SEAM(1);

    if (IN(2)) {
        pg8::Gemm g{X + 256, W1t, 512, 256, 256}; pg8::GroupOrder S{768, 6, G, bx};
        pg8::EpiSsm1 E{X};
        pg8::gemm_phase(ldsb, g, S, E);
        for (int r = gt; r < T; r += NGT) { float s = 0.f;
#pragma unroll
            for (int j = 0; j < 4; ++j) { const f32x4 v = *(const GAS f32x4*)(stQ + (size_t)r * 16 + 4 * j); s += (v.x + v.y) + (v.z + v.w); }
            rstd_q[r] = 1.0f / sqrtf(s * (1.0f / QLAT) + EPS); float s2 = 0.f;
#pragma unroll
            for (int j = 0; j < 2; ++j) { const f32x4 v = *(const GAS f32x4*)(stKV + (size_t)r * 8 + 4 * j); s2 += (v.x + v.y) + (v.z + v.w); }
            rstd_kv[r] = 1.0f / sqrtf(s2 * (1.0f / KVLAT) + EPS); }
    }
    SEAM(2);

    if (IN(3)) {
        if (wave < 4) { const int task = vcu * 4 + wave;
            if (task < 1024) { const int seq = task >> 8, g = (task >> 1) & 127, dir = task & 1, p = lane;
                const int c0 = seq < 2 ? seq * 512 : 1024 + (seq - 2) * 256, nc = seq < 2 ? 512 : 256;
                const double dt = exp((double)args.in[10][dir * 128 + g]); const double are = args.in[4][(dir * 128 + g) * 64 + p], aim = args.in[5][(dir * 128 + g) * 64 + p];
                const double mag = exp(16.0 * dt * are); double sn, cs; sincos_d(16.0 * dt * aim, sn, cs);
                const float ar = (float)(mag * cs), ai = (float)(mag * sn);
                bf16* Xg = X + (size_t)g * NCHUNK * 512 + dir * 128 + p;
                float zr = 0.f, zi = 0.f;
                for (int cb = 0; cb < nc; cb += 16) {
                    unsigned short sre[16], sim[16];
#pragma unroll
                    for (int i = 0; i < 16; ++i) { const int c = dir ? (c0 + nc - 1 - (cb + i)) : (c0 + cb + i); sre[i] = Xg[(size_t)c * 512]; sim[i] = Xg[(size_t)c * 512 + 64]; }
#pragma unroll
                    for (int i = 0; i < 16; ++i) { const int c = dir ? (c0 + nc - 1 - (cb + i)) : (c0 + cb + i);
                        Xg[(size_t)c * 512] = (bf16)f2bf(zr); Xg[(size_t)c * 512 + 64] = (bf16)f2bf(zi);
                        const float sr = bf2f(sre[i]), si = bf2f(sim[i]); const float nr = ar * zr - ai * zi + sr, ni = ar * zi + ai * zr + si; zr = nr; zi = ni; }
                }
            }
        }
        __syncthreads();
        { pg8::Gemm g{qlat, Wq, QLAT, QLAT, QLAT}; pg8::StaticOrder S; S.init(T, QW, G, bx); pg8::EpiQ E{rstd_q, bufA, ropetab}; pg8::gemm_phase(ldsb, g, S, E); }
        { pg8::Gemm g{kvlat, Wkv, KVLAT, KVLAT, KVLAT}; pg8::StaticOrder S; S.init(T, KVW, G, bx); pg8::EpiKV E{rstd_kv, kvb}; pg8::gemm_phase(ldsb, g, S, E); }
    }
    SEAM(3);

    if (IN(4)) {
        pg8::Gemm g{X, W2t, 512, 512, 512}; pg8::GroupOrder S{768, 6, G, bx};
        pg8::EpiSsm2 E{gact};
        pg8::gemm_phase(ldsb, g, S, E);
    }
    SEAM(4);

    if (IN(5)) {
#ifndef NO_GLU
        { pg8::Gemm g{gact, Wglu, MIXW, MIXW, MIXW}; pg8::StaticOrder S; S.init(T, MIXW, G, bx); pg8::EpiGlu E{gact, bufB, stA}; pg8::gemm_phase(ldsb, g, S, E); }
#endif
#ifndef NO_ATTN
        const int xcd = vcu >> 5, cc = vcu & 31; const int nun = (G == 256) ? 6 : (1536 - bx + G - 1) / G;
#pragma unroll 1
        for (int i2 = 0; i2 < PROBE_ATTN * nun; ++i2) { const int i = i2 % nun;
            int bh, qb, seq, rowbase;
            if (G == 256) { if (i < 4) { bh = xcd * 4 + i; qb = cc; seq = 8192; } else { bh = xcd * 4 + 2 * (i - 4) + (cc >> 4); qb = cc & 15; seq = 4096; } }
            else { const int uidx = bx + i * G; if (uidx < 1024) { bh = uidx >> 5; qb = uidx & 31; seq = 8192; } else { const int v = uidx - 1024; bh = v >> 4; qb = v & 15; seq = 4096; } }
            const int b = bh >> 4, h = bh & 15; rowbase = (seq == 8192) ? b * 8192 : 16384 + b * 4096;
            __syncthreads();
            attn::attn_unit(bufA + (size_t)(rowbase + qb * 256) * QW + h * 192, kvb + (size_t)rowbase * KVW + h * 256, kvb + (size_t)rowbase * KVW + h * 256 + 128,
                            krope + (size_t)rowbase * 64, bufB + (size_t)(rowbase + qb * 256) * DM + 2048 + h * 128, stB + (size_t)(rowbase + qb * 256) * 16 + h, seq, (char*)lds);
        }
#endif
    }
    SEAM(5);

    if (IN(6)) {
        for (int r = gt; r < T; r += NGT) { float s = 0.f;
#pragma unroll
            for (int j = 0; j < 8; ++j) { const f32x4 v = *(const GAS f32x4*)(stA + (size_t)r * 32 + 4 * j); s += (v.x + v.y) + (v.z + v.w); }
            const float r1 = 1.0f / sqrtf(s * (1.0f / MIXW) + EPS); float s2 = 0.f;
#pragma unroll
            for (int j = 0; j < 4; ++j) { const f32x4 v = *(const GAS f32x4*)(stB + (size_t)r * 16 + 4 * j); s2 += (v.x + v.y) + (v.z + v.w); }
            const float r2 = 1.0f / sqrtf(s2 * (1.0f / MIXW) + EPS); r2v[r] = r2; ratio[r] = r1 / r2; }
    }
    SEAM(6);

#pragma unroll 1
    for (int rep = 0; rep < PROBE_P7; ++rep)
    if (IN(7)) {
        pg8::Gemm g{bufB, Wout, DM, DM, DM}; pg8::StaticOrder S; S.init(T, DM, G, bx);
        pg8::EpiWout E{x_p, x_s, r2v, ratio, args.out, bufA, stA};
        pg8::gemm_phase(ldsb, g, S, E);
    }
    SEAM(7);

    if (IN(8)) {
        for (int r = gt; r < T; r += NGT) { float s = 0.f;
#pragma unroll
            for (int j = 0; j < 16; ++j) { const f32x4 v = *(const GAS f32x4*)(stA + (size_t)r * 64 + 4 * j); s += (v.x + v.y) + (v.z + v.w); }
            rstd_x1[r] = 1.0f / sqrtf(s * (1.0f / DM) + EPS); }
    }
    SEAM(8);

#ifdef PROBE_KLOOP
    if (IN(9)) {
#pragma unroll 1
        for (int ch = 0; ch < 3; ++ch) { pg8::Gemm g{bufA + (size_t)(ch * 8192) * DM, Wug, DM, DM, DM}; pg8::StaticOrder S; S.init(8192, 2 * DFF, G, bx); pg8::EpiNull E0; pg8::gemm_phase(ldsb, g, S, E0); }
    }
#endif
#pragma unroll 1
    for (int ch2 = 0; ch2 < 3 * PROBE_FA; ++ch2) {
        const int ch = ch2 / PROBE_FA; const bool lastrep = (ch2 % PROBE_FA) == PROBE_FA - 1;
        const int rb = ch * 8192;
        if (IN(9 + 3 * ch)) {
            pg8::Gemm g{bufA + (size_t)rb * DM, Wug, DM, DM, DM}; pg8::StaticOrder S; S.init(8192, 2 * DFF, G, bx);
            pg8::EpiFfnA E{rstd_x1, rb, bufB, hup, hgate, args.in[23], args.in[24]};
            pg8::gemm_phase(ldsb, g, S, E);
        }
        SEAM(9 + 3 * ch);
        if (lastrep && IN(10 + 3 * ch)) {
            const float* cw = args.in[23]; const float* cb = args.in[24];
            for (int i = gt; i < 128 * 2 * (DFF / 8); i += NGT) { const int f0 = (i % (DFF / 8)) * 8, sw = i / (DFF / 8), strip = sw >> 1, which = sw & 1;
                const int lrow = strip * 64 + (which ? 63 : 0), grow = rb + lrow, pos = pos_of(grow), len = len_of(grow);
                v4u up0, up1, up2;
                if (which == 0) { up1 = *(const GAS v4u*)(hup + ((size_t)strip * 4 + 0) * DFF + f0); up2 = *(const GAS v4u*)(hup + ((size_t)strip * 4 + 1) * DFF + f0);
                    up0 = (pos == 0) ? (v4u){0u, 0u, 0u, 0u} : *(const GAS v4u*)(hup + ((size_t)(strip - 1) * 4 + 3) * DFF + f0); }
                else { up0 = *(const GAS v4u*)(hup + ((size_t)strip * 4 + 2) * DFF + f0); up1 = *(const GAS v4u*)(hup + ((size_t)strip * 4 + 3) * DFF + f0);
                    up2 = (pos == len - 1) ? (v4u){0u, 0u, 0u, 0u} : *(const GAS v4u*)(hup + ((size_t)(strip + 1) * 4 + 0) * DFF + f0); }
                const v4u gt4 = *(const GAS v4u*)(hgate + ((size_t)strip * 2 + which) * DFF + f0);
                unsigned ow[4];
#pragma unroll
                for (int k = 0; k < 4; ++k) { const int f = f0 + 2 * k;
                    const float a0 = bflo(up0[k]), a1 = bflo(up1[k]), a2 = bflo(up2[k]), b0 = bfhi(up0[k]), b1 = bfhi(up1[k]), b2 = bfhi(up2[k]);
                    const float c0 = cw[f] * a0 + cw[DFF + f] * a1 + cw[2 * DFF + f] * a2 + cb[f], c1 = cw[f + 1] * b0 + cw[DFF + f + 1] * b1 + cw[2 * DFF + f + 1] * b2 + cb[f + 1];
                    ow[k] = pk2(c0 * sigmoidf_fast(c0) * bflo(gt4[k]), c1 * sigmoidf_fast(c1) * bfhi(gt4[k])); }
                *(GAS v4u*)(bufB + (size_t)lrow * DFF + f0) = (v4u){ow[0], ow[1], ow[2], ow[3]}; }
        }
        if (lastrep) SEAM(10 + 3 * ch);
        if (lastrep && IN(11 + 3 * ch)) {
            pg8::Gemm g{bufB, Wdn, DFF, DFF, DFF}; pg8::StaticOrder S; S.init(8192, DM, G, bx);
            pg8::EpiDown E{args.out, rb, stA};
            pg8::gemm_phase(ldsb, g, S, E);
        }
        if (lastrep) SEAM(11 + 3 * ch);
    }

    if (IN(18)) {
        const float* gf = args.in[26];
        for (int m = gw; m < T; m += NGW) { const float s = wave_sum(stA[(size_t)m * 64 + lane]); const float rs = 1.0f / sqrtf(s * (1.0f / DM) + EPS);
            GAS f32x4* xr = (GAS f32x4*)(args.out + (size_t)m * DM) + lane; const GAS f32x4* gr = (const GAS f32x4*)gf + lane;
#pragma unroll
            for (int j = 0; j < 16; ++j) { const f32x4 v = xr[64 * j], gg = gr[64 * j]; xr[64 * j] = v * rs * gg; } }
    }
#undef IN
#undef SEAM
}

constexpr int N_PHASES = 19;
extern "C" void kernel_launch(void* const* d_in, const int* in_sizes, int n_in, void* d_out, int out_size, void* d_ws, size_t ws_size, hipStream_t stream) {
    static int grid = 0;
    if (grid == 0) {
        if (n_in != 27 || out_size != T * DM || ws_size < WS_END) { fprintf(stderr, "kernel_launch: unexpected shapes (n_in %d out %d ws %zu)\n", n_in, out_size, ws_size); grid = -1; return; }
        int dev = 0, cus = 0, per_cu = 0;
        if (hipGetDevice(&dev) != hipSuccess || hipDeviceGetAttribute(&cus, hipDeviceAttributeMultiprocessorCount, dev) != hipSuccess) { grid = -1; return; }
        if (hipFuncSetAttribute((const void*)enc_fwd, hipFuncAttributeMaxDynamicSharedMemorySize, LDS_BYTES) != hipSuccess) { fprintf(stderr, "kernel_launch: hipFuncSetAttribute failed\n"); grid = -1; return; }
        if (hipOccupancyMaxActiveBlocksPerMultiprocessor(&per_cu, (const void*)enc_fwd, NWAVES * 64, LDS_BYTES) != hipSuccess || per_cu < 1) { fprintf(stderr, "kernel_launch: occupancy query says %d\n", per_cu); }
        (void)hipGetLastError();
        grid = cus;
    }
    if (grid < 0) return;
    if (hipMemsetAsync((char*)d_ws + WS_CTL, 0, CTL_ZERO_BYTES, stream) != hipSuccess) return;
    Args a{};
    for (int i = 0; i < 27; ++i) a.in[i] = (const float*)d_in[i];
    a.out = (float*)d_out; a.ws = (unsigned char*)d_ws;
#ifndef MK_N_LAUNCHES
#define MK_N_LAUNCHES 1
#endif
    if (MK_N_LAUNCHES == 1) { a.ph_lo = 0; a.ph_hi = N_PHASES; hipLaunchKernelGGL(enc_fwd, dim3(grid), dim3(NWAVES * 64), LDS_BYTES, stream, a); }
    else { for (int p = 0; p < N_PHASES; ++p) { a.ph_lo = p; a.ph_hi = p + 1; hipLaunchKernelGGL(enc_fwd, dim3(grid), dim3(NWAVES * 64), LDS_BYTES, stream, a); } }
    const hipError_t le = hipPeekAtLastError();
    if (le != hipSuccess) fprintf(stderr, "kernel_launch: launch failed: %s\n", hipGetErrorName(le));
}
```

Measured before the change: 10.08 ms.

## Keep residual stream in bf16, software-pipeline attention loop, widen weight transposes

Several unrelated changes land together. The fp32 residual write in the Wout epilogue is dropped, and the FFN-down epilogue accumulates into the existing bf16 copy instead of an fp32 buffer, so the final norm reads bf16. The attention kernel moves the rotary query fragments into LDS to save registers and unrolls the KV loop by two so QK^T of one tile overlaps with softmax and PV of the previous one. The weight transpose items now handle 64-column blocks using f32x2 loads, and the kernel prologue turns workspace pointers into per-phase macros to ease register pressure. Keeping the residual in bf16 cuts memory traffic but also lowers the precision of the residual accumulation.

```diff
diff --git a/kernel.hip b/kernel.hip
--- a/kernel.hip
+++ b/kernel.hip
@@ -304,7 +304,7 @@
 };
 struct EpiWout {
     static constexpr bool PERM = true, MIDK = true;
-    const float* xp; const float* xs; const float* r2; const float* ratio; float* xres; bf16_t* x1b; float* stA;
+    const float* xp; const float* xs; const float* r2; const float* ratio; bf16_t* x1b; float* stA;
     __device__ __forceinline__ void midk(f32x4 (&acc)[2][2][4][2], const Unit& u, int wr, int fr) const {
         EPI_ROWS; const GAS float* rp = (const GAS float*)(ratio + row0); LAUNDER(rp);
 #pragma unroll
@@ -319,8 +319,8 @@
     __device__ __forceinline__ void operator()(const f32x4 (&acc)[2][2][4][2], const Unit& u, int wr, int wc, int fr, int fq) const {
         EPI_ROWS; const int c0 = u.pn * 256 + wc * 32 + 8 * fq; const int rowt = u.pm * 256;
         const GAS float* xin = (const GAS float*)(rowt < 16384 ? xp + (size_t)row0 * DM : xs + (size_t)(row0 - 16384) * DM) + c0;
-        const GAS float* rsp = (const GAS float*)(r2 + row0); GAS float* xo = (GAS float*)xres + (size_t)row0 * DM + c0; GAS bf16_t* bo = (GAS bf16_t*)x1b + (size_t)row0 * DM + c0; GAS float* sp = (GAS float*)stA + (size_t)row0 * 64 + u.pn * 4 + wc;
-        LAUNDER(xin); LAUNDER(rsp); LAUNDER(xo); LAUNDER(bo); LAUNDER(sp);
+        const GAS float* rsp = (const GAS float*)(r2 + row0); GAS bf16_t* bo = (GAS bf16_t*)x1b + (size_t)row0 * DM + c0; GAS float* sp = (GAS float*)stA + (size_t)row0 * 64 + u.pn * 4 + wc;
+        LAUNDER(xin); LAUNDER(rsp); LAUNDER(bo); LAUNDER(sp);
 #pragma unroll
         for (int ai = 0; ai < 2; ++ai)
 #pragma unroll
@@ -329,7 +329,6 @@
                 for (int bj = 0; bj < 2; ++bj) {
                     const f32x4 v0 = *(const GAS f32x4*)(xin + ro + bj * 128) + acc[ai][bj][m][0] * rs, v1 = *(const GAS f32x4*)(xin + ro + bj * 128 + 4) + acc[ai][bj][m][1] * rs;
                     ss += sq8(v0, v1);
-                    *(GAS f32x4*)(xo + ro + bj * 128) = v0; *(GAS f32x4*)(xo + ro + bj * 128 + 4) = v1;
                     *(GAS u32x4*)(bo + ro + bj * 128) = pack8(v0, v1); }
                 ss = red_fq(ss); if (fq == 0) sp[(size_t)(ai * 128 + m * 16) * 64] = ss; }
     }
@@ -387,18 +386,19 @@
 };
 struct EpiDown {
     static constexpr bool PERM = true, MIDK = false;
-    float* xres; int row_base; float* stA;
+    bf16_t* xb; int row_base; float* stA;
     __device__ __forceinline__ void midk(f32x4 (&)[2][2][4][2], const Unit&, int, int) const {}
     __device__ __forceinline__ void operator()(const f32x4 (&acc)[2][2][4][2], const Unit& u, int wr, int wc, int fr, int fq) const {
-        EPI_ROWS; GAS float* xo = (GAS float*)xres + (size_t)(row_base + row0) * DM + u.pn * 256 + wc * 32 + 8 * fq; GAS float* sp = (GAS float*)stA + (size_t)(row_base + row0) * 64 + u.pn * 4 + wc; LAUNDER(xo); LAUNDER(sp);
+        EPI_ROWS; GAS bf16_t* xo = (GAS bf16_t*)xb + (size_t)(row_base + row0) * DM + u.pn * 256 + wc * 32 + 8 * fq; GAS float* sp = (GAS float*)stA + (size_t)(row_base + row0) * 64 + u.pn * 4 + wc; LAUNDER(xo); LAUNDER(sp);
 #pragma unroll
         for (int ai = 0; ai < 2; ++ai)
 #pragma unroll
             for (int m = 0; m < 4; ++m) { float ss = 0.f; const size_t ro = (size_t)(ai * 128 + m * 16) * DM;
 #pragma unroll
-                for (int bj = 0; bj < 2; ++bj) { GAS float* p = xo + ro + bj * 128;
-                    const f32x4 v0 = *(const f32x4*)p + acc[ai][bj][m][0], v1 = *(const GAS f32x4*)(p + 4) + acc[ai][bj][m][1];
-                    ss += sq8(v0, v1); *(f32x4*)p = v0; *(GAS f32x4*)(p + 4) = v1; }
+                for (int bj = 0; bj < 2; ++bj) { GAS bf16_t* p = xo + ro + bj * 128; const u32x4 w = *(const GAS u32x4*)p; const f32x4 a0 = acc[ai][bj][m][0], a1 = acc[ai][bj][m][1];
+                    f32x4 v0, v1; v0[0] = bflo(w.x) + a0[0]; v0[1] = bfhi(w.x) + a0[1]; v0[2] = bflo(w.y) + a0[2]; v0[3] = bfhi(w.y) + a0[3];
+                    v1[0] = bflo(w.z) + a1[0]; v1[1] = bfhi(w.z) + a1[1]; v1[2] = bflo(w.w) + a1[2]; v1[3] = bfhi(w.w) + a1[3];
+                    ss += sq8(v0, v1); *(GAS u32x4*)p = pack8(v0, v1); }
                 ss = red_fq(ss); if (fq == 0) sp[(size_t)(ai * 128 + m * 16) * 64] = ss; }
     }
 };
@@ -414,7 +414,7 @@
 constexpr float THR = 8.f;
 constexpr int LDQ = 3072, LDK = 4096, LDR = 64, LDO = 4096;
 constexpr int SHM_V = KVBLK * 128 * 2, SHM_K = KVBLK * 128 * 2, SHM_R = KVBLK * 64 * 2;
-constexpr int OFF_V = 0, OFF_K = 2 * SHM_V, OFF_R = OFF_K + 2 * SHM_K, OFF_WS = OFF_R + 2 * SHM_R, SHM_ATTN = OFF_WS + NW * 64 * 4;
+constexpr int OFF_V = 0, OFF_K = 2 * SHM_V, OFF_R = OFF_K + 2 * SHM_K, OFF_WS = OFF_R + 2 * SHM_R, OFF_QR = OFF_WS + NW * 64 * 4, SHM_ATTN = OFF_QR + NW * 4096;
 #define KSWZ(row, colB) ((row) * 256 + ((colB) ^ (((row) & 7) << 4)))
 #define RSWZ(row, ch) ((row) * 128 + ((((ch) ^ (((row) >> 1) & 7))) << 4))
 #define SBAR() __builtin_amdgcn_sched_barrier(0)
@@ -458,7 +458,7 @@
   PK4(p0, 0, pa0); PK4(p0, 8, pa1); PK4(p1, 0, pa2); PK4(p1, 8, pa3);
 #undef PK4
 }
-__device__ __forceinline__ void qkt(f32x16& p0, f32x16& p1, const char* Ks, const char* Rs, const bf16x8* qr, int r32, int hi) {
+__device__ __forceinline__ void qkt(f32x16& p0, f32x16& p1, const char* Ks, const char* Rs, const bf16x8* qr, const char* qrl, int r32, int hi) {
   p0 = f32x16{}; p1 = f32x16{};
 #pragma unroll
   for (int g4 = 0; g4 < 2; ++g4) {
@@ -474,8 +474,9 @@
   for (int d0 = 0; d0 < 4; ++d0) { const int ch = d0 * 2 + hi;
     bf16x8 b0 = *reinterpret_cast<const bf16x8*>(Rs + RSWZ(r32, ch));
     bf16x8 b1 = *reinterpret_cast<const bf16x8*>(Rs + RSWZ(32 + r32, ch));
-    p0 = __builtin_amdgcn_mfma_f32_32x32x16_bf16(b0, qr[8 + d0], p0, 0, 0, 0);
-    p1 = __builtin_amdgcn_mfma_f32_32x32x16_bf16(b1, qr[8 + d0], p1, 0, 0, 0); }
+    const bf16x8 qf = *reinterpret_cast<const bf16x8*>(qrl + d0 * 1024);
+    p0 = __builtin_amdgcn_mfma_f32_32x32x16_bf16(b0, qf, p0, 0, 0, 0);
+    p1 = __builtin_amdgcn_mfma_f32_32x32x16_bf16(b1, qf, p1, 0, 0, 0); }
 }
 __device__ __forceinline__ int v_st(int k, int c) { const int kk = (k & ~0xC) | ((k & 4) << 1) | ((k & 8) >> 1); return ((kk >> 3) * 4 + (c >> 5)) * 512 + ((kk & 7) * 32 + (c & 31)) * 2; }
 __device__ __forceinline__ int v_rd_base(int lane) { return ((lane & 3) << 3) | (((lane >> 2) & 3) << 6) | (((lane >> 4) & 1) << 5) | (((lane >> 5) & 1) << 8); }
@@ -504,10 +505,13 @@
   const int tid = tid_l, wid = tid >> 6, lane = tid & 63, r32 = lane & 31, hi = lane >> 5;
   char* V_lds = lds + OFF_V; char* K_lds = lds + OFF_K; char* R_lds = lds + OFF_R;
   float* ws = (float*)(lds + OFF_WS) + wid * 64; float* li_l = ws; float* al_l = ws + 32;
-  float m_reg = -1e30f, l_reg = 0; f32x16 o[4] = {}; bf16x8 qr[12];
+  float m_reg = -1e30f, l_reg = 0; f32x16 o[4] = {}; bf16x8 qr[8];
   const bf16* Qw = Qb + (long)(wid * QBLK + r32) * LDQ + hi * 8;
 #pragma unroll
-  for (int d0 = 0; d0 < 12; ++d0) qr[d0] = *reinterpret_cast<const bf16x8*>(Qw + d0 * 16);
+  for (int d0 = 0; d0 < 8; ++d0) qr[d0] = *reinterpret_cast<const bf16x8*>(Qw + d0 * 16);
+  char* qrl = lds + OFF_QR + wid * 4096 + lane * 16;
+#pragma unroll
+  for (int d0 = 0; d0 < 4; ++d0) *reinterpret_cast<bf16x8*>(qrl + d0 * 1024) = *reinterpret_cast<const bf16x8*>(Qw + (8 + d0) * 16);
   const int sr = tid >> 4, sc = (tid & 15) * 8, vst0 = v_st(sr, sc), vst1 = v_st(32 + sr, sc);
   const int rr_ = tid >> 3, rch = tid & 7, rst = RSWZ(rr_, rch);
   const int vb0 = (int)(uintptr_t)V_lds + v_rd_base(lane);
@@ -523,20 +527,32 @@
 #define SWAIT() asm volatile("s_waitcnt vmcnt(0)" ::: "memory")
 #define RESC(a) do { if (__any((a) < 1.f)) { if (hi == 0) al_l[r32] = (a); asm volatile("s_waitcnt lgkmcnt(0)" ::: "memory"); \
     _Pragma("unroll") for (int d = 0; d < 4; ++d) _Pragma("unroll") for (int r = 0; r < 16; ++r) o[d][r] *= al_l[crow(r, hi)]; } } while (0)
-  f32x16 p0, p1; float mn, al; bf16x8 pa0, pa1, pa2, pa3; const int NT = seq / KVBLK;
+  f32x16 pA0, pA1, pB0, pB1; float mnA, mnB, alA, alB; bf16x8 pa0, pa1, pa2, pa3; const int NT = seq / KVBLK;
   SLOAD(0, 0); asm volatile("s_waitcnt vmcnt(0)" ::: "memory"); SWRITE(0, 0); __syncthreads();
+  qkt(pA0, pA1, K_lds, R_lds, qr, qrl, r32, hi); partialSM(pA0, pA1, m_reg, mnA, alA);
+  SLOAD(0, KVBLK);
+  SWAIT(); SWRITE(1, 0); __syncthreads();
 #pragma unroll 1
-  for (int j = 0; j < NT; ++j) {
-    const int b = j & 1;
-    if (j + 1 < NT) SLOAD(0, (j + 1) * KVBLK);
-    SBAR(); qkt(p0, p1, K_lds + b * SHM_K, R_lds + b * SHM_R, qr, r32, hi);
-    partialSM(p0, p1, m_reg, mn, al);
-    RESC(al);
-    finishSM(p0, p1, al, l_reg, pa0, pa1, pa2, pa3); SBAR();
-    pv_d0(o, vb0 + b * SHM_V, pa0, pa1, pa2, pa3);
-    if (j + 1 < NT) { SWRITE(b ^ 1, 0); }
-    __syncthreads();
+  for (int j = 1; j + 1 < NT; j += 2) {
+    SBAR(); qkt(pB0, pB1, K_lds + SHM_K, R_lds + SHM_R, qr, qrl, r32, hi);
+    finishSM(pA0, pA1, alA, l_reg, pa0, pa1, pa2, pa3); SBAR();
+    SLOAD(0, (j + 1) * KVBLK); SBAR();
+    pv_d0(o, vb0, pa0, pa1, pa2, pa3); partialSM(pB0, pB1, m_reg, mnB, alB);
+    __syncthreads(); SWAIT(); SWRITE(0, 0);
+    RESC(alB); __syncthreads();
+    SBAR(); qkt(pA0, pA1, K_lds, R_lds, qr, qrl, r32, hi);
+    finishSM(pB0, pB1, alB, l_reg, pa0, pa1, pa2, pa3); SBAR();
+    SLOAD(0, (j + 2) * KVBLK); SBAR();
+    pv_d0(o, vb0 + SHM_V, pa0, pa1, pa2, pa3); partialSM(pA0, pA1, m_reg, mnA, alA);
+    __syncthreads(); SWAIT(); SWRITE(1, 0);
+    RESC(alA); __syncthreads();
   }
+  SBAR(); qkt(pB0, pB1, K_lds + SHM_K, R_lds + SHM_R, qr, qrl, r32, hi);
+  finishSM(pA0, pA1, alA, l_reg, pa0, pa1, pa2, pa3); SBAR();
+  pv_d0(o, vb0, pa0, pa1, pa2, pa3); partialSM(pB0, pB1, m_reg, mnB, alB);
+  __syncthreads(); RESC(alB);
+  finishSM(pB0, pB1, alB, l_reg, pa0, pa1, pa2, pa3); SBAR();
+  pv_d0(o, vb0 + SHM_V, pa0, pa1, pa2, pa3);
   if (hi == 0) li_l[r32] = l_reg; asm volatile("s_waitcnt lgkmcnt(0)" ::: "memory");
   GAS bf16* Ow = (GAS bf16*)Ob + (long)(wid * QBLK + 4 * hi) * LDO + r32; GAS float* stw = (GAS float*)st + (long)(wid * QBLK + 4 * hi) * 16;
   asm volatile("" : "+v"(Ow), "+v"(stw));
@@ -657,21 +673,26 @@
 }
 template <class RowMap>
 __device__ __forceinline__ void transpose_item(const float* W, int K, int N, bf16* WT, const float* g1, const float* g2, int ksplit, RowMap rm, LAS float* scr, int item, int lane) {
-    const int nblk = N / 32, kb = item / nblk, nb = item % nblk, k0 = 64 * kb, n0 = 32 * nb;
-    float wv[32];
-    const GAS float* wp = (const GAS float*)W + (size_t)(k0 + (lane >> 5)) * N + n0 + (lane & 31);
-#pragma unroll
-    for (int i = 0; i < 32; ++i) wv[i] = wp[(size_t)(2 * i) * N];
-#pragma unroll
-    for (int i = 0; i < 32; ++i) { const int kk = 2 * i + (lane >> 5), k = k0 + kk; const float gn = g1 ? (k < ksplit ? g1[k] : g2[k - ksplit]) : 1.0f;
-        scr[kk * 33 + (lane & 31)] = wv[i] * gn; }
-    LDS_WAIT(); asm volatile("" ::: "memory");
+    const int nblk = N / 64, kb = item / nblk, nb = item % nblk, k0 = 64 * kb, n0 = 64 * nb;
+    f32x2 wv[32];
+    const GAS f32x2* wp = (const GAS f32x2*)((const GAS float*)W + (size_t)(k0 + (lane >> 5)) * N + n0) + (lane & 31);
+#pragma unroll
+    for (int i = 0; i < 32; ++i) wv[i] = *(const GAS f32x2*)((const GAS float*)wp + (size_t)(2 * i) * N);
+    float gn[32];
+#pragma unroll
+    for (int i = 0; i < 32; ++i) { const int k = k0 + 2 * i + (lane >> 5); gn[i] = g1 ? (k < ksplit ? g1[k] : g2[k - ksplit]) : 1.0f; }
     const int c = lane & 7;
 #pragma unroll
-    for (int j = 0; j < 4; ++j) { const int n = (lane >> 3) + 8 * j; const LAS float* s = scr + (8 * c) * 33 + n;
-        v4u o; o.x = pg8::cvt_pk_bf16(s[0 * 33], s[1 * 33]); o.y = pg8::cvt_pk_bf16(s[2 * 33], s[3 * 33]); o.z = pg8::cvt_pk_bf16(s[4 * 33], s[5 * 33]); o.w = pg8::cvt_pk_bf16(s[6 * 33], s[7 * 33]);
-        *(GAS v4u*)(WT + (size_t)rm(n0 + n) * K + k0 + 8 * c) = o; }
-    LDS_WAIT(); asm volatile("" ::: "memory");
+    for (int sub = 0; sub < 2; ++sub) {
+#pragma unroll
+        for (int i = 0; i < 32; ++i) { const int kk = 2 * i + (lane >> 5); scr[kk * 33 + (lane & 31)] = (sub ? wv[i].y : wv[i].x) * gn[i]; }
+        LDS_WAIT(); asm volatile("" ::: "memory");
+#pragma unroll
+        for (int j = 0; j < 4; ++j) { const int nl = (lane >> 3) + 8 * j; const LAS float* s = scr + (8 * c) * 33 + nl;
+            v4u o; o.x = pg8::cvt_pk_bf16(s[0 * 33], s[1 * 33]); o.y = pg8::cvt_pk_bf16(s[2 * 33], s[3 * 33]); o.z = pg8::cvt_pk_bf16(s[4 * 33], s[5 * 33]); o.w = pg8::cvt_pk_bf16(s[6 * 33], s[7 * 33]);
+            *(GAS v4u*)(WT + (size_t)rm(n0 + 2 * nl + sub) * K + k0 + 8 * c) = o; }
+        LDS_WAIT(); asm volatile("" ::: "memory");
+    }
 }
 struct RmId  { __device__ __forceinline__ int operator()(int n) const { return n; } };
 struct RmWin { __device__ __forceinline__ int operator()(int n) const { if (n < 2944) return n; if (n < 3456) return n + 128; const int i = n - 3456; return 3584 + (i < 32 ? 2 * i : 2 * (i - 32) + 1); } };
@@ -765,24 +786,46 @@
     extern __shared__ __attribute__((aligned(16))) unsigned char lds[];
     LAS unsigned char* ldsb = (LAS unsigned char*)lds;
     volatile LAS unsigned* MISC = (volatile LAS unsigned*)(ldsb + MISC_OFF);
-    const int tid = threadIdx.x, lane = tid & 63, wave = __builtin_amdgcn_readfirstlane(tid >> 6);
     const int G = gridDim.x, bx = blockIdx.x; const int vcu = (G % 8 == 0) ? (bx % 8) * (G / 8) + bx / 8 : bx;
-    const int gw = vcu * NWAVES + wave, NGW = G * NWAVES, gt = vcu * (NWAVES * 64) + tid, NGT = G * NWAVES * 64;
-    unsigned char* ws = args.ws; unsigned char* outb = (unsigned char*)args.out;
-    gu32* ctl = (gu32*)(ws + WS_CTL);
-    const float* x_p = args.in[0]; const float* x_s = args.in[1];
-    float* rstd_x = (float*)(ws + WS_RSTDX); float* rstd_q = (float*)(ws + WS_RSTDQ); float* rstd_kv = (float*)(ws + WS_RSTDKV);
-    float* r2v = (float*)(ws + WS_R2); float* ratio = (float*)(ws + WS_RATIO); float* rstd_x1 = (float*)(ws + WS_RSTDX1);
-    float* stA = (float*)(ws + WS_STA); float* stB = (float*)(ws + WS_STB); float* stQ = (float*)(ws + WS_STQ); float* stKV = (float*)(ws + WS_STKV);
-    float* ropetab = (float*)(ws + WS_ROPE);
-    bf16* Wi = (bf16*)(ws + WS_WIN); bf16* Wglu = (bf16*)(ws + WS_WGLU); bf16* Wq = (bf16*)(ws + WS_WQ); bf16* Wkv = (bf16*)(ws + WS_WKV); bf16* Wout = (bf16*)(ws + WS_WOUT);
-    bf16* Wug = (bf16*)(ws + WS_WUG); bf16* Wdn = (bf16*)(ws + WS_WDN); bf16* W1t = (bf16*)(ws + WS_W1T); bf16* W2t = (bf16*)(ws + WS_W2T);
-    bf16* bufA = (bf16*)(ws + WS_A); bf16* bufB = (bf16*)(ws + WS_B);
-    bf16* qlat = (bf16*)(ws + WS_QLAT); bf16* kvlat = (bf16*)(ws + WS_KVLAT); bf16* krope = (bf16*)(ws + WS_KROPE); bf16* gact = (bf16*)(ws + WS_GACT);
-    bf16* hup = (bf16*)(ws + WS_HUP); bf16* hgate = (bf16*)(ws + WS_HGATE);
-    bf16* X = (bf16*)(outb + OUT_X); bf16* kvb = (bf16*)(outb + OUT_KV);
-
-    for (int u = tid; u < (LDS_BYTES - LDSCTL_OFF) / 4; u += NWAVES * 64) ((LAS unsigned*)(ldsb + LDSCTL_OFF))[u] = 0u;
+    const int NGW = G * NWAVES, NGT = G * NWAVES * 64;
+    gu32* ctl = (gu32*)(args.ws + WS_CTL);
+#define PHB unsigned char* wsl = args.ws; unsigned char* outl = (unsigned char*)args.out; asm volatile("" : "+s"(wsl), "+s"(outl)); \
+    int tid = threadIdx.x; asm volatile("" : "+v"(tid)); const int lane = tid & 63, wave = __builtin_amdgcn_readfirstlane(tid >> 6); \
+    const int gw = vcu * NWAVES + wave, gt = vcu * (NWAVES * 64) + tid; (void)lane; (void)gw; (void)gt; (void)wsl; (void)outl
+#define x_p (args.in[0])
+#define x_s (args.in[1])
+#define rstd_x ((float*)(wsl + WS_RSTDX))
+#define rstd_q ((float*)(wsl + WS_RSTDQ))
+#define rstd_kv ((float*)(wsl + WS_RSTDKV))
+#define r2v ((float*)(wsl + WS_R2))
+#define ratio ((float*)(wsl + WS_RATIO))
+#define rstd_x1 ((float*)(wsl + WS_RSTDX1))
+#define stA ((float*)(wsl + WS_STA))
+#define stB ((float*)(wsl + WS_STB))
+#define stQ ((float*)(wsl + WS_STQ))
+#define stKV ((float*)(wsl + WS_STKV))
+#define ropetab ((float*)(wsl + WS_ROPE))
+#define Wi ((bf16*)(wsl + WS_WIN))
+#define Wglu ((bf16*)(wsl + WS_WGLU))
+#define Wq ((bf16*)(wsl + WS_WQ))
+#define Wkv ((bf16*)(wsl + WS_WKV))
+#define Wout ((bf16*)(wsl + WS_WOUT))
+#define Wug ((bf16*)(wsl + WS_WUG))
+#define Wdn ((bf16*)(wsl + WS_WDN))
+#define W1t ((bf16*)(wsl + WS_W1T))
+#define W2t ((bf16*)(wsl + WS_W2T))
+#define bufA ((bf16*)(wsl + WS_A))
+#define bufB ((bf16*)(wsl + WS_B))
+#define qlat ((bf16*)(wsl + WS_QLAT))
+#define kvlat ((bf16*)(wsl + WS_KVLAT))
+#define krope ((bf16*)(wsl + WS_KROPE))
+#define gact ((bf16*)(wsl + WS_GACT))
+#define hup ((bf16*)(wsl + WS_HUP))
+#define hgate ((bf16*)(wsl + WS_HGATE))
+#define X ((bf16*)(outl + OUT_X))
+#define kvb ((bf16*)(outl + OUT_KV))
+#define xoutf ((float*)outl)
+    for (int u = threadIdx.x; u < (LDS_BYTES - LDSCTL_OFF) / 4; u += NWAVES * 64) ((LAS unsigned*)(ldsb + LDSCTL_OFF))[u] = 0u;
     __syncthreads();
     XcdBarrier bar = xcd_barrier_post((unsigned*)(ctl + CW_BAR), MISC + 8);
     const int lo = args.ph_lo, hi = args.ph_hi;
@@ -795,10 +838,11 @@
 #pragma unroll 1
     for (int rep = 0; rep < PROBE_P0; ++rep)
     if (IN(0)) {
+        PHB;
         if (rep) __syncthreads();
         if (vcu < 128) ssm_weights_group(vcu, args.in[4], args.in[5], args.in[6], args.in[7], args.in[8], args.in[9], args.in[10], args.in[11], W1t, W2t, (LAS float*)ldsb, tid);
         LAS float* scr = (LAS float*)(ldsb + wave * 16384);
-        constexpr int I_IN = 64 * 110, I_GLU = 32 * 64, I_Q = 14 * 96, I_KV = 8 * 128, I_OUT = 64 * 128, I_UP = 64 * 344, I_DN = 172 * 128;
+        constexpr int I_IN = 64 * 55, I_GLU = 32 * 32, I_Q = 14 * 48, I_KV = 8 * 64, I_OUT = 64 * 64, I_UP = 64 * 172, I_DN = 172 * 64;
         constexpr int NITEMS = I_IN + I_GLU + I_Q + I_KV + I_OUT + 2 * I_UP + I_DN;
         for (int it = gw; it < NITEMS; it += NGW) {
             int r = it;
@@ -829,6 +873,7 @@
 #pragma unroll 1
     for (int rep = 0; rep < PROBE_P1; ++rep)
     if (IN(1)) {
+        PHB;
         pg8::Gemm g{bufA, Wi, DM, DM, DM}; pg8::StaticOrder S; S.init(T, 3840, G, bx);
         pg8::EpiWin E{rstd_x, X, qlat, kvlat, krope, stQ, stKV, ropetab};
         pg8::gemm_phase(ldsb, g, S, E);
@@ -836,6 +881,7 @@
     SEAM(1);
 
     if (IN(2)) {
+        PHB;
         pg8::Gemm g{X + 256, W1t, 512, 256, 256}; pg8::GroupOrder S{768, 6, G, bx};
         pg8::EpiSsm1 E{X};
         pg8::gemm_phase(ldsb, g, S, E);
@@ -850,6 +896,7 @@
     SEAM(2);
 
     if (IN(3)) {
+        PHB;
         if (wave < 4) { const int task = vcu * 4 + wave;
             if (task < 1024) { const int seq = task >> 8, g = (task >> 1) & 127, dir = task & 1, p = lane;
                 const int c0 = seq < 2 ? seq * 512 : 1024 + (seq - 2) * 256, nc = seq < 2 ? 512 : 256;
@@ -876,6 +923,7 @@
     SEAM(3);
 
     if (IN(4)) {
+        PHB;
         pg8::Gemm g{X, W2t, 512, 512, 512}; pg8::GroupOrder S{768, 6, G, bx};
         pg8::EpiSsm2 E{gact};
         pg8::gemm_phase(ldsb, g, S, E);
@@ -883,6 +931,7 @@
     SEAM(4);
 
     if (IN(5)) {
+        PHB;
 #ifndef NO_GLU
         { pg8::Gemm g{gact, Wglu, MIXW, MIXW, MIXW}; pg8::StaticOrder S; S.init(T, MIXW, G, bx); pg8::EpiGlu E{gact, bufB, stA}; pg8::gemm_phase(ldsb, g, S, E); }
 #endif
@@ -903,6 +952,7 @@
     SEAM(5);
 
     if (IN(6)) {
+        PHB;
         for (int r = gt; r < T; r += NGT) { float s = 0.f;
 #pragma unroll
             for (int j = 0; j < 8; ++j) { const f32x4 v = *(const GAS f32x4*)(stA + (size_t)r * 32 + 4 * j); s += (v.x + v.y) + (v.z + v.w); }
@@ -916,13 +966,15 @@
 #pragma unroll 1
     for (int rep = 0; rep < PROBE_P7; ++rep)
     if (IN(7)) {
+        PHB;
         pg8::Gemm g{bufB, Wout, DM, DM, DM}; pg8::StaticOrder S; S.init(T, DM, G, bx);
-        pg8::EpiWout E{x_p, x_s, r2v, ratio, args.out, bufA, stA};
+        pg8::EpiWout E{x_p, x_s, r2v, ratio, bufA, stA};
         pg8::gemm_phase(ldsb, g, S, E);
     }
     SEAM(7);
 
     if (IN(8)) {
+        PHB;
         for (int r = gt; r < T; r += NGT) { float s = 0.f;
 #pragma unroll
             for (int j = 0; j < 16; ++j) { const f32x4 v = *(const GAS f32x4*)(stA + (size_t)r * 64 + 4 * j); s += (v.x + v.y) + (v.z + v.w); }
@@ -932,6 +984,7 @@
 
 #ifdef PROBE_KLOOP
     if (IN(9)) {
+        PHB;
 #pragma unroll 1
         for (int ch = 0; ch < 3; ++ch) { pg8::Gemm g{bufA + (size_t)(ch * 8192) * DM, Wug, DM, DM, DM}; pg8::StaticOrder S; S.init(8192, 2 * DFF, G, bx); pg8::EpiNull E0; pg8::gemm_phase(ldsb, g, S, E0); }
     }
@@ -941,12 +994,14 @@
         const int ch = ch2 / PROBE_FA; const bool lastrep = (ch2 % PROBE_FA) == PROBE_FA - 1;
         const int rb = ch * 8192;
         if (IN(9 + 3 * ch)) {
+        PHB;
             pg8::Gemm g{bufA + (size_t)rb * DM, Wug, DM, DM, DM}; pg8::StaticOrder S; S.init(8192, 2 * DFF, G, bx);
             pg8::EpiFfnA E{rstd_x1, rb, bufB, hup, hgate, args.in[23], args.in[24]};
             pg8::gemm_phase(ldsb, g, S, E);
         }
         SEAM(9 + 3 * ch);
         if (lastrep && IN(10 + 3 * ch)) {
+        PHB;
             const float* cw = args.in[23]; const float* cb = args.in[24];
             for (int i = gt; i < 128 * 2 * (DFF / 8); i += NGT) { const int f0 = (i % (DFF / 8)) * 8, sw = i / (DFF / 8), strip = sw >> 1, which = sw & 1;
                 const int lrow = strip * 64 + (which ? 63 : 0), grow = rb + lrow, pos = pos_of(grow), len = len_of(grow);
@@ -966,19 +1021,23 @@
         }
         if (lastrep) SEAM(10 + 3 * ch);
         if (lastrep && IN(11 + 3 * ch)) {
+        PHB;
             pg8::Gemm g{bufB, Wdn, DFF, DFF, DFF}; pg8::StaticOrder S; S.init(8192, DM, G, bx);
-            pg8::EpiDown E{args.out, rb, stA};
+            pg8::EpiDown E{bufA, rb, stA};
             pg8::gemm_phase(ldsb, g, S, E);
         }
         if (lastrep) SEAM(11 + 3 * ch);
     }
 
     if (IN(18)) {
+        PHB;
         const float* gf = args.in[26];
         for (int m = gw; m < T; m += NGW) { const float s = wave_sum(stA[(size_t)m * 64 + lane]); const float rs = 1.0f / sqrtf(s * (1.0f / DM) + EPS);
-            GAS f32x4* xr = (GAS f32x4*)(args.out + (size_t)m * DM) + lane; const GAS f32x4* gr = (const GAS f32x4*)gf + lane;
-#pragma unroll
-            for (int j = 0; j < 16; ++j) { const f32x4 v = xr[64 * j], gg = gr[64 * j]; xr[64 * j] = v * rs * gg; } }
+            const GAS v4u* xr = (const GAS v4u*)(bufA + (size_t)m * DM) + lane; GAS f32x4* orow = (GAS f32x4*)(xoutf + (size_t)m * DM) + 2 * lane; const GAS f32x4* gr = (const GAS f32x4*)gf + 2 * lane;
+#pragma unroll
+            for (int j = 0; j < 8; ++j) { const v4u w = xr[64 * j]; const f32x4 g0 = gr[128 * j], g1 = gr[128 * j + 1];
+                orow[128 * j] = (f32x4){bflo(w.x) * rs * g0[0], bfhi(w.x) * rs * g0[1], bflo(w.y) * rs * g0[2], bfhi(w.y) * rs * g0[3]};
+                orow[128 * j + 1] = (f32x4){bflo(w.z) * rs * g1[0], bfhi(w.z) * rs * g1[1], bflo(w.w) * rs * g1[2], bfhi(w.w) * rs * g1[3]}; } }
     }
 #undef IN
 #undef SEAM
```

Result: no change. 9.924 ms (-1.5%).
